# Kernel tuning notes

Measured on AMD Instinct MI355X. Metric: run time of the kernel, lower is better.

## Reference

```python
"""Hybrid streaming-encoder residual block with Hymba-style parallel head groups.

Inputs:
  x : (BATCH, SEQ, D_MODEL) residual stream
  p : (DEPTH, BATCH, SEQ, 256) per-layer input embeddings
  plus all learned weights (see setup_inputs).
Output: (BATCH, SEQ, D_MODEL).

Per layer i:
  h  = rmsnorm(x)
  z  = h @ W_in  (columns partitioned: MLA q-latent | MLA kv-latent | MLA rope key | diff q | diff k | diff v)
  x += concat[MLA heads (8 x 64), differential-attention heads (4 x 128)] @ W_out
  x += W_down( silu(causal_dwconv3(h2 W_gate)) * (h2 W_up) ),  h2 = rmsnorm(x)
  x += sigmoid(rmsnorm(x) W_pg) * (p[i] W_pp)
All attention uses the block-causal chunk mask (CHUNK frames per chunk).
"""
import math
import jax
import jax.numpy as jnp
from jax import lax

D_MODEL = 1024
BATCH = 4
SEQ = 8192
DEPTH = 1

CHUNK = 64
Q_BLOCK = 128
PLE_DIM = 256
EPS = 1e-6
NEG_INF = -1e30

MLA_HEADS = 8
MLA_Q_RANK = 256
MLA_KV_RANK = 128
MLA_NOPE = 64
MLA_ROPE = 32
MLA_QK = MLA_NOPE + MLA_ROPE
MLA_V = 64
ROPE_THETA = 10000.0

DIFF_HEADS = 4
DIFF_QK = 64
DIFF_V = 2 * DIFF_QK

MIX_WIDTH = MLA_HEADS * MLA_V + DIFF_HEADS * DIFF_V

NUM_BUCKETS = 32
MAX_DISTANCE = 1024

D_FF = 2816
CONV_WIDTH = 3

OFF_Q_LAT = 0
OFF_KV_LAT = OFF_Q_LAT + MLA_Q_RANK
OFF_K_ROPE = OFF_KV_LAT + MLA_KV_RANK
OFF_DIFF_Q = OFF_K_ROPE + MLA_ROPE
OFF_DIFF_K = OFF_DIFF_Q + DIFF_HEADS * 2 * DIFF_QK
OFF_DIFF_V = OFF_DIFF_K + DIFF_HEADS * 2 * DIFF_QK
IN_COLS = OFF_DIFF_V + DIFF_HEADS * DIFF_V


def lambda_init(layer):
    return 0.8 - 0.6 * math.exp(-0.3 * layer)


def rms_norm(x, g):
    xf = x.astype(jnp.float32)
    y = xf * lax.rsqrt(jnp.mean(xf * xf, axis=-1, keepdims=True) + EPS)
    return (y * g.astype(jnp.float32)).astype(x.dtype)


def apply_rope(t, pos):
    half = t.shape[-1] // 2
    inv_freq = ROPE_THETA ** (-jnp.arange(half, dtype=jnp.float32) / half)
    ang = pos.astype(jnp.float32)[:, None] * inv_freq[None, :]
    cos = jnp.cos(ang)[None, :, None, :].astype(t.dtype)
    sin = jnp.sin(ang)[None, :, None, :].astype(t.dtype)
    t1, t2 = t[..., :half], t[..., half:]
    return jnp.concatenate([t1 * cos - t2 * sin, t2 * cos + t1 * sin], axis=-1)


def t5_bucket(rel):
    nb = NUM_BUCKETS // 2
    max_exact = nb // 2
    sign_off = (rel > 0).astype(jnp.int32) * nb
    n = jnp.abs(rel)
    nf = jnp.maximum(n, 1).astype(jnp.float32)
    large = max_exact + (jnp.log(nf / max_exact) / math.log(MAX_DISTANCE / max_exact)
                         * (nb - max_exact)).astype(jnp.int32)
    large = jnp.minimum(large, nb - 1)
    return sign_off + jnp.where(n < max_exact, n, large)


def block_indices(blk, seq):
    q_idx = blk * Q_BLOCK + jnp.arange(Q_BLOCK, dtype=jnp.int32)
    k_idx = jnp.arange(seq, dtype=jnp.int32)
    return q_idx, k_idx


def chunk_allowed(q_idx, k_idx):
    return (k_idx[None, :] // CHUNK) <= (q_idx[:, None] // CHUNK)


def to_blocks(t):
    b, s, h, d = t.shape
    return t.reshape(b, s // Q_BLOCK, Q_BLOCK, h, d).transpose(1, 0, 3, 2, 4)


def from_blocks(t):
    n, b, h, qb, d = t.shape
    return t.transpose(1, 0, 3, 2, 4).reshape(b, n * qb, h, d)


def mla_group(q_lat, kv_lat, k_rope, pos, q_lat_g, w_uq, kv_lat_g, w_ukv, q_g, k_g):
    b, s, _ = q_lat.shape
    q = (rms_norm(q_lat, q_lat_g) @ w_uq).reshape(b, s, MLA_HEADS, MLA_QK)
    kv = (rms_norm(kv_lat, kv_lat_g) @ w_ukv).reshape(b, s, MLA_HEADS, MLA_NOPE + MLA_V)
    k_nope, v = kv[..., :MLA_NOPE], kv[..., MLA_NOPE:]
    k_r = jnp.broadcast_to(k_rope[:, :, None, :], (b, s, MLA_HEADS, MLA_ROPE))
    k = jnp.concatenate([k_nope, k_r], axis=-1)
    q = rms_norm(q, q_g)
    k = rms_norm(k, k_g)
    q = jnp.concatenate([q[..., :MLA_NOPE], apply_rope(q[..., MLA_NOPE:], pos)], axis=-1)
    k = jnp.concatenate([k[..., :MLA_NOPE], apply_rope(k[..., MLA_NOPE:], pos)], axis=-1)
    k_t = k.transpose(0, 2, 1, 3)
    v_t = v.transpose(0, 2, 1, 3)
    scale = MLA_QK ** -0.5

    def one_block(args):
        qb, blk = args
        q_idx, k_idx = block_indices(blk, s)
        allowed = chunk_allowed(q_idx, k_idx)
        logits = jnp.einsum('bhqd,bhkd->bhqk', qb, k_t).astype(jnp.float32) * scale
        logits = jnp.where(allowed[None, None], logits, NEG_INF)
        probs = jax.nn.softmax(logits, axis=-1).astype(v_t.dtype)
        return jnp.einsum('bhqk,bhkd->bhqd', probs, v_t)

    o = lax.map(one_block, (to_blocks(q), jnp.arange(s // Q_BLOCK, dtype=jnp.int32)))
    return from_blocks(o).reshape(b, s, MLA_HEADS * MLA_V)


def diff_group(dq, dk, dv, q_g, k_g, lq1, lk1, lq2, lk2, out_g, rel_bias, lam_init):
    b, s, _ = dq.shape
    q = rms_norm(dq.reshape(b, s, DIFF_HEADS, 2, DIFF_QK), q_g)
    k = rms_norm(dk.reshape(b, s, DIFF_HEADS, 2, DIFF_QK), k_g)
    k_t = k.transpose(0, 2, 3, 1, 4)
    v_t = dv.reshape(b, s, DIFF_HEADS, DIFF_V).transpose(0, 2, 1, 3)
    f32 = jnp.float32
    lam = (jnp.exp(jnp.sum(lq1.astype(f32) * lk1.astype(f32)))
           - jnp.exp(jnp.sum(lq2.astype(f32) * lk2.astype(f32))) + lam_init)
    scale = DIFF_QK ** -0.5
    table = rel_bias.astype(f32)

    def one_block(args):
        qb, blk = args
        qb = qb.reshape(b, DIFF_HEADS, Q_BLOCK, 2, DIFF_QK)
        q_idx, k_idx = block_indices(blk, s)
        allowed = chunk_allowed(q_idx, k_idx)
        bias = table[t5_bucket(k_idx[None, :] - q_idx[:, None])].transpose(2, 0, 1)
        logits = jnp.einsum('bhqmd,bhmkd->bhmqk', qb, k_t).astype(f32) * scale
        logits = logits + bias[None, :, None]
        logits = jnp.where(allowed[None, None, None], logits, NEG_INF)
        probs = jax.nn.softmax(logits, axis=-1)
        attn = (probs[:, :, 0] - lam * probs[:, :, 1]).astype(v_t.dtype)
        return jnp.einsum('bhqk,bhkd->bhqd', attn, v_t)

    qf = q.reshape(b, s, DIFF_HEADS, 2 * DIFF_QK)
    o = lax.map(one_block, (to_blocks(qf), jnp.arange(s // Q_BLOCK, dtype=jnp.int32)))
    o = rms_norm(from_blocks(o), out_g) * (1.0 - lam_init)
    return o.reshape(b, s, DIFF_HEADS * DIFF_V)


def conv_ffn(h, w_gate, w_up, conv_w, conv_b, w_down):
    s = h.shape[1]
    g = h @ w_gate
    gp = jnp.pad(g, ((0, 0), (CONV_WIDTH - 1, 0), (0, 0)))
    conv = conv_b
    for j in range(CONV_WIDTH):
        conv = conv + gp[:, j:j + s, :] * conv_w[j]
    return (jax.nn.silu(conv) * (h @ w_up)) @ w_down


def setup_inputs(seed: int = 0) -> dict:
    key = jax.random.key(seed)
    ks = jax.random.split(key, 28)
    f32 = jnp.float32

    def nrm(k, shape, scale):
        return jax.random.normal(k, shape, dtype=f32) * scale

    def gain(k, shape):
        return 1.0 + 0.1 * jax.random.normal(k, shape, dtype=f32)

    return {
        'x': nrm(ks[0], (BATCH, SEQ, D_MODEL), 1.0),
        'p': nrm(ks[1], (DEPTH, BATCH, SEQ, PLE_DIM), 1.0),
        'attn_norm_g': gain(ks[2], (DEPTH, D_MODEL)),
        'w_in': nrm(ks[3], (DEPTH, D_MODEL, IN_COLS), D_MODEL ** -0.5),
        'q_lat_norm_g': gain(ks[4], (DEPTH, MLA_Q_RANK)),
        'w_uq': nrm(ks[5], (DEPTH, MLA_Q_RANK, MLA_HEADS * MLA_QK), MLA_Q_RANK ** -0.5),
        'kv_lat_norm_g': gain(ks[6], (DEPTH, MLA_KV_RANK)),
        'w_ukv': nrm(ks[7], (DEPTH, MLA_KV_RANK, MLA_HEADS * (MLA_NOPE + MLA_V)), MLA_KV_RANK ** -0.5),
        'mla_q_norm_g': gain(ks[8], (DEPTH, MLA_QK)),
        'mla_k_norm_g': gain(ks[9], (DEPTH, MLA_QK)),
        'diff_q_norm_g': gain(ks[10], (DEPTH, DIFF_QK)),
        'diff_k_norm_g': gain(ks[11], (DEPTH, DIFF_QK)),
        'lambda_q1': nrm(ks[12], (DEPTH, DIFF_QK), 0.1),
        'lambda_k1': nrm(ks[13], (DEPTH, DIFF_QK), 0.1),
        'lambda_q2': nrm(ks[14], (DEPTH, DIFF_QK), 0.1),
        'lambda_k2': nrm(ks[15], (DEPTH, DIFF_QK), 0.1),
        'diff_out_norm_g': gain(ks[16], (DEPTH, DIFF_V)),
        'rel_bias': nrm(ks[17], (NUM_BUCKETS, DIFF_HEADS), 0.5),
        'w_out': nrm(ks[18], (DEPTH, MIX_WIDTH, D_MODEL), MIX_WIDTH ** -0.5),
        'ffn_norm_g': gain(ks[19], (DEPTH, D_MODEL)),
        'w_gate': nrm(ks[20], (DEPTH, D_MODEL, D_FF), D_MODEL ** -0.5),
        'w_up': nrm(ks[21], (DEPTH, D_MODEL, D_FF), D_MODEL ** -0.5),
        'conv_w': nrm(ks[22], (DEPTH, CONV_WIDTH, D_FF), CONV_WIDTH ** -0.5),
        'conv_b': nrm(ks[23], (DEPTH, D_FF), 0.02),
        'w_down': nrm(ks[24], (DEPTH, D_FF, D_MODEL), D_FF ** -0.5),
        'ple_norm_g': gain(ks[25], (DEPTH, D_MODEL)),
        'w_ple_gate': nrm(ks[26], (DEPTH, D_MODEL, D_MODEL), D_MODEL ** -0.5),
        'w_ple_proj': nrm(ks[27], (DEPTH, PLE_DIM, D_MODEL), PLE_DIM ** -0.5),
    }


def reference(x, p, attn_norm_g, w_in, q_lat_norm_g, w_uq, kv_lat_norm_g, w_ukv,
              mla_q_norm_g, mla_k_norm_g, diff_q_norm_g, diff_k_norm_g,
              lambda_q1, lambda_k1, lambda_q2, lambda_k2, diff_out_norm_g, rel_bias,
              w_out, ffn_norm_g, w_gate, w_up, conv_w, conv_b, w_down,
              ple_norm_g, w_ple_gate, w_ple_proj):
    s = x.shape[1]
    pos = jnp.arange(s, dtype=jnp.int32)
    for i in range(DEPTH):
        h = rms_norm(x, attn_norm_g[i])
        z = h @ w_in[i]
        y_mla = mla_group(z[..., OFF_Q_LAT:OFF_KV_LAT], z[..., OFF_KV_LAT:OFF_K_ROPE],
                          z[..., OFF_K_ROPE:OFF_DIFF_Q], pos,
                          q_lat_norm_g[i], w_uq[i], kv_lat_norm_g[i], w_ukv[i],
                          mla_q_norm_g[i], mla_k_norm_g[i])
        y_diff = diff_group(z[..., OFF_DIFF_Q:OFF_DIFF_K], z[..., OFF_DIFF_K:OFF_DIFF_V],
                            z[..., OFF_DIFF_V:IN_COLS],
                            diff_q_norm_g[i], diff_k_norm_g[i],
                            lambda_q1[i], lambda_k1[i], lambda_q2[i], lambda_k2[i],
                            diff_out_norm_g[i], rel_bias, lambda_init(i))
        x = x + jnp.concatenate([y_mla, y_diff], axis=-1) @ w_out[i]
        x = x + conv_ffn(rms_norm(x, ffn_norm_g[i]), w_gate[i], w_up[i], conv_w[i], conv_b[i], w_down[i])
        gate = jax.nn.sigmoid(rms_norm(x, ple_norm_g[i]) @ w_ple_gate[i])
        x = x + gate * (p[i] @ w_ple_proj[i])
    return x
```

## Files before the change

kernel.hip:

```cpp
#include <hip/hip_runtime.h>
#include <cstdio>
#include <cstdint>
#include <cmath>

#define LAS __attribute__((address_space(3)))
#define GAS __attribute__((address_space(1)))
typedef unsigned short bf16_t;
typedef short bf16x8 __attribute__((ext_vector_type(8)));
typedef short s16x4 __attribute__((ext_vector_type(4)));
typedef float f32x2 __attribute__((ext_vector_type(2)));
typedef float f32x4 __attribute__((ext_vector_type(4)));
typedef float f32x16 __attribute__((ext_vector_type(16)));
typedef unsigned u32x2 __attribute__((ext_vector_type(2)));
typedef unsigned u32x4 __attribute__((ext_vector_type(4)));
typedef __bf16 bf16x2_t __attribute__((ext_vector_type(2)));

constexpr int D_MODEL = 1024, BATCH = 4, SEQ = 8192, PLE_DIM = 256, T_TOK = BATCH * SEQ;
constexpr int D_FF = 2816;
constexpr int OFF_Q_LAT = 0, OFF_KV_LAT = 256, OFF_K_ROPE = 384, OFF_DIFF_Q = 416, OFF_DIFF_K = 928, OFF_DIFF_V = 1440, IN_COLS = 1952;
constexpr float EPS = 1e-6f;
constexpr float LOG2E = 1.4426950408889634f;
constexpr int ZLD = 1024;
constexpr int Z_DQ = 512;
__host__ __device__ __forceinline__ size_t kimg(int nch, int bh, int t, int c, int r) { return ((((size_t)bh * (SEQ / 64) + t) * nch + c) * 64 + r) * 8; }
__host__ __device__ __forceinline__ size_t vimg(int nd, int bh, int t, int d0, int ks, int r16, int col) { return ((((size_t)bh * (SEQ / 64) + t) * nd + d0) * 4 + ks) * 512 + r16 * 32 + col; }

__device__ __forceinline__ unsigned cvtpk(float lo, float hi) { f32x2 v = {lo, hi}; bf16x2_t b = __builtin_convertvector(v, bf16x2_t); return __builtin_bit_cast(unsigned, b); }
__device__ __forceinline__ float bf2f(short h) { return __uint_as_float(((unsigned)(unsigned short)h) << 16); }
__device__ __forceinline__ float bflo(unsigned w) { return __uint_as_float(w << 16); }
__device__ __forceinline__ float bfhi(unsigned w) { return __uint_as_float(w & 0xffff0000u); }

namespace pg8 {
constexpr int BM = 256, BK = 64, HALF = 128, HTB = HALF * BK * 2, STAGE_BYTES = 8 * HTB, NXCD = 8, WGM = 8;
__host__ __device__ __forceinline__ int lds_byte(int r, int c) { const int st = (r >> 4) * 2 + (c >> 5), rr = r & 15, cc = c & 31, ob = rr * 64 + cc * 2; return st * 1024 + (ob ^ (((ob >> 9) & 1) << 5)); }
__host__ __device__ __forceinline__ void stage_rc(int b, int& R, int& C) { const int st = b / 1024, sb = b % 1024, swz = sb ^ (((sb >> 9) & 1) << 5); R = (st >> 1) * 16 + swz / 64; C = (st & 1) * 32 + (swz % 64) / 2; }
__host__ __device__ __forceinline__ int perm32(int rho) { const int n = rho >> 4, i = rho & 15; return 8 * (i >> 2) + 4 * n + (i & 3); }

struct Unit { int pm, pn; };
struct Gemm { const bf16_t* A; const bf16_t* Bt; int M, N, K, lda; };

struct StaticOrder {
    int nM, nN, nwg, G, c;
    __host__ __device__ void init(int M, int N, int G_, int c_) { nM = M / BM; nN = N / BM; nwg = nM * nN; G = G_; c = c_; }
    __host__ __device__ bool next(int i, Unit& u) const {
        const long L = (long)i * G + c; if (L >= nwg) return false;
        int wgid = (int)L; { const int q = nwg / NXCD, r = nwg % NXCD, xcd = wgid % NXCD, off = wgid / NXCD; wgid = (xcd < r ? xcd * (q + 1) : r * (q + 1) + (xcd - r) * q) + off; }
        const int nig = WGM * nN, gid = wgid / nig, fm = gid * WGM, gsz = (nM - fm) < WGM ? (nM - fm) : WGM;
        u.pm = fm + ((wgid % nig) % gsz); u.pn = (wgid % nig) / gsz; return true;
    }
};

template <class Epi, class Sched>
__device__ __forceinline__ void gemm_phase(LAS unsigned char* lds, const Gemm g, const Sched& S, const Epi& E) {
    const int tid = threadIdx.x, wid = __builtin_amdgcn_readfirstlane(tid >> 6), lane = tid & 63, wr = wid >> 2, wc = wid & 3, fr = lane & 15, fq = lane >> 4;
    const int K = g.K, nt = K / BK, lda = g.lda;
    unsigned voffA[2], voffB[2];
#pragma unroll
    for (int i = 0; i < 2; ++i) { int R, C; stage_rc(tid * 16 + i * 8192, R, C); const int Rb = (R & ~31) + perm32(R & 31);
        voffA[i] = (unsigned)(R * lda + C) * 2u; voffB[i] = (unsigned)(Rb * K + C) * 2u; }
    const size_t kstep = (size_t)(BK * 2);
    const size_t hstepA = (size_t)HALF * lda * 2, hstepB = (size_t)HALF * K * 2;
    const size_t tstepA = 2 * hstepA, tstepB = 2 * hstepB;
    const unsigned ldsw = (unsigned)wid * 1024u;
    const int aoff = lds_byte(wr * 64 + fr, fq * 8), boff = lds_byte(wc * 32 + fr, fq * 8);
#define PG8_SA(b, h) (((b) * 2 + (h)) * HTB)
#define PG8_SB(b, h) ((4 + (b) * 2 + (h)) * HTB)
#define PG8_STAGE(bufoff, gbase, voff) do { _Pragma("unroll") for (int _i = 0; _i < 2; ++_i) \
        __builtin_amdgcn_global_load_lds((const unsigned*)((const char*)(gbase) + (voff)[_i]), (LAS unsigned*)(lds + (bufoff) + ldsw + _i * 8192), 16, 0, 0); } while (0)
#define PG8_LDA(dst, b, h) do { _Pragma("unroll") for (int m = 0; m < 4; ++m) _Pragma("unroll") for (int k = 0; k < 2; ++k) dst[m][k] = *(const LAS bf16x8*)(lds + PG8_SA(b, h) + aoff + m * 2048 + k * 1024); } while (0)
#define PG8_LDB(dst, b, h) do { _Pragma("unroll") for (int n = 0; n < 2; ++n) _Pragma("unroll") for (int k = 0; k < 2; ++k) dst[n][k] = *(const LAS bf16x8*)(lds + PG8_SB(b, h) + boff + n * 2048 + k * 1024); } while (0)
#define PG8_MMA(ai, bj, At, Bt) do { __builtin_amdgcn_s_setprio(1); _Pragma("unroll") for (int m = 0; m < 4; ++m) _Pragma("unroll") for (int n = 0; n < 2; ++n) _Pragma("unroll") for (int k = 0; k < 2; ++k) \
        acc[ai][bj][m][n] = __builtin_amdgcn_mfma_f32_16x16x32_bf16(Bt[n][k], At[m][k], acc[ai][bj][m][n], 0, 0, 0); __builtin_amdgcn_s_setprio(0); } while (0)
#define PG8_WAIT_V(n) asm volatile("s_waitcnt vmcnt(" #n ")" ::: "memory")
#define PG8_WAIT_L(n) asm volatile("s_waitcnt lgkmcnt(" #n ")" ::: "memory")
#define PG8_BAR __builtin_amdgcn_s_barrier()
#define PG8_SCHED __builtin_amdgcn_sched_barrier(0)
    Unit cur, nxt; int ui = 0;
    if (!S.next(0, cur)) return;
    f32x4 acc[2][2][4][2];
#pragma unroll
    for (int a = 0; a < 2; ++a)
#pragma unroll
        for (int b = 0; b < 2; ++b)
#pragma unroll
            for (int m = 0; m < 4; ++m)
#pragma unroll
                for (int n = 0; n < 2; ++n) acc[a][b][m][n] = (f32x4){0.f, 0.f, 0.f, 0.f};
    bf16x8 At[4][2], B0[2][2], B1[2][2];
    const char* cA = (const char*)g.A + (size_t)cur.pm * tstepA; const char* cB = (const char*)g.Bt + (size_t)cur.pn * tstepB;
    PG8_STAGE(PG8_SB(0, 0), cB, voffB); PG8_STAGE(PG8_SB(0, 1), cB + hstepB, voffB); PG8_STAGE(PG8_SA(0, 0), cA, voffA); PG8_STAGE(PG8_SA(0, 1), cA + hstepA, voffA);
    if (wr == 1) PG8_BAR;
    PG8_WAIT_V(2); PG8_BAR;
    PG8_STAGE(PG8_SB(1, 0), cB + kstep, voffB); PG8_STAGE(PG8_SA(1, 0), cA + kstep, voffA); PG8_STAGE(PG8_SB(1, 1), cB + hstepB + kstep, voffB);
    PG8_WAIT_V(6); PG8_BAR;
    for (;;) {
        const bool has_next = S.next(ui + 1, nxt);
        const char* nA = has_next ? (const char*)g.A + (size_t)nxt.pm * tstepA : cA; const char* nB = has_next ? (const char*)g.Bt + (size_t)nxt.pn * tstepB : cB;
#pragma unroll 1
        for (int t = 0; t < nt; t += 2) {
            const bool last = (t == nt - 2);
            const char* a1 = cA + (size_t)(t + 1) * kstep;
            const char* a2 = last ? nA : cA + (size_t)(t + 2) * kstep; const char* b2 = last ? nB : cB + (size_t)(t + 2) * kstep;
            const char* a3 = a2 + kstep; const char* b3 = b2 + kstep;
            PG8_LDB(B0, 0, 0); PG8_LDB(B1, 0, 1); PG8_SCHED; PG8_LDA(At, 0, 0); PG8_STAGE(PG8_SA(1, 1), a1 + hstepA, voffA);
            PG8_WAIT_V(8); PG8_WAIT_L(0); PG8_BAR; PG8_MMA(0, 0, At, B0); PG8_MMA(0, 1, At, B1); PG8_BAR; PG8_SCHED;
            PG8_LDA(At, 0, 1); PG8_STAGE(PG8_SB(0, 0), b2, voffB); PG8_STAGE(PG8_SB(0, 1), b2 + hstepB, voffB); PG8_STAGE(PG8_SA(0, 0), a2, voffA);
            PG8_WAIT_V(8); PG8_WAIT_L(0); PG8_BAR; PG8_MMA(1, 0, At, B0); PG8_MMA(1, 1, At, B1); PG8_BAR; PG8_SCHED;
            PG8_LDB(B0, 1, 0); PG8_LDB(B1, 1, 1); PG8_SCHED; PG8_LDA(At, 1, 0); PG8_STAGE(PG8_SA(0, 1), a2 + hstepA, voffA);
            PG8_WAIT_V(8); PG8_WAIT_L(0); PG8_BAR; PG8_MMA(0, 0, At, B0); PG8_MMA(0, 1, At, B1); PG8_BAR; PG8_SCHED;
            PG8_LDA(At, 1, 1); PG8_STAGE(PG8_SB(1, 0), b3, voffB); PG8_STAGE(PG8_SB(1, 1), b3 + hstepB, voffB); PG8_STAGE(PG8_SA(1, 0), a3, voffA);
            PG8_WAIT_V(8); PG8_WAIT_L(0); PG8_BAR; PG8_MMA(1, 0, At, B0); PG8_MMA(1, 1, At, B1); PG8_BAR; PG8_SCHED;
        }
        if (wr == 0) PG8_BAR;
        E(acc, cur, wr, wc, fr, fq);
        if (!has_next) break;
#pragma unroll
        for (int a = 0; a < 2; ++a)
#pragma unroll
            for (int b = 0; b < 2; ++b)
#pragma unroll
                for (int m = 0; m < 4; ++m)
#pragma unroll
                    for (int n = 0; n < 2; ++n) acc[a][b][m][n] = (f32x4){0.f, 0.f, 0.f, 0.f};
        cur = nxt; cA = nA; cB = nB; ++ui;
        if (wr == 1) PG8_BAR;
    }
    PG8_WAIT_V(0);
    PG8_BAR;
#undef PG8_SA
#undef PG8_SB
#undef PG8_STAGE
#undef PG8_LDA
#undef PG8_LDB
#undef PG8_MMA
#undef PG8_WAIT_V
#undef PG8_WAIT_L
#undef PG8_BAR
#undef PG8_SCHED
}
}

constexpr int NWAVES_C = 8;
typedef f32x4 AccT[2][2][4][2];
__device__ __forceinline__ u32x4 pack8(const f32x4 a, const f32x4 b) { u32x4 w; w.x = cvtpk(a[0], a[1]); w.y = cvtpk(a[2], a[3]); w.z = cvtpk(b[0], b[1]); w.w = cvtpk(b[2], b[3]); return w; }
__device__ __forceinline__ float sq4(const f32x4 a) { return (a[0] * a[0] + a[1] * a[1]) + (a[2] * a[2] + a[3] * a[3]); }
__device__ __forceinline__ float red_fq(float s) { s += __shfl_xor(s, 16); s += __shfl_xor(s, 32); return s; }

struct EpiIn {
    bf16_t* Z; bf16_t* DKI; bf16_t* DVI; float* SSQ; float* SSKV; float* KRR; float* KRSS; const float* rope; const float* gdq; const float* gdk; const float* gmk;
    __device__ __forceinline__ void operator()(const AccT& acc, const pg8::Unit& u, int wr, int wc, int fr, int fq) const {
        const int pn = u.pn, row0 = u.pm * 256 + wr * 64 + fr;
        if (pn >= 6) {
#pragma unroll
            for (int ai = 0; ai < 2; ++ai)
#pragma unroll
                for (int m = 0; m < 4; ++m) { const int row = row0 + ai * 128 + m * 16, b = row >> 13, sq = row & (SEQ - 1);
#pragma unroll
                    for (int bj = 0; bj < 2; ++bj) { const int p = (pn - 6) * 256 + bj * 128 + wc * 32 + 8 * fq;
                        *(u32x4*)(DVI + vimg(4, b * 4 + (p >> 7), sq >> 6, (p & 127) >> 5, (sq & 63) >> 4, sq & 15, p & 31)) = pack8(acc[ai][bj][m][0], acc[ai][bj][m][1]); } }
        } else if (pn == 0) {
#pragma unroll
            for (int ai = 0; ai < 2; ++ai)
#pragma unroll
                for (int m = 0; m < 4; ++m) { const int row = row0 + ai * 128 + m * 16; bf16_t* rp = Z + (size_t)row * ZLD + pn * 256 + wc * 32 + 8 * fq; float s = 0.f;
#pragma unroll
                    for (int bj = 0; bj < 2; ++bj) { *(u32x4*)(rp + bj * 128) = pack8(acc[ai][bj][m][0], acc[ai][bj][m][1]); s += sq4(acc[ai][bj][m][0]) + sq4(acc[ai][bj][m][1]); }
                    if (pn == 0) { s = red_fq(s); if (fq == 0) SSQ[(size_t)row * 4 + wc] = s; } }
        } else if (pn == 1) {
#pragma unroll
            for (int ai = 0; ai < 2; ++ai)
#pragma unroll
                for (int m = 0; m < 4; ++m) { const int row = row0 + ai * 128 + m * 16;
                    *(u32x4*)(Z + (size_t)row * ZLD + 256 + wc * 32 + 8 * fq) = pack8(acc[ai][0][m][0], acc[ai][0][m][1]);
                    float s = red_fq(sq4(acc[ai][0][m][0]) + sq4(acc[ai][0][m][1])); if (fq == 0) SSKV[(size_t)row * 4 + wc] = s;
                    if (wc == 0) {
                        const f32x4 v0 = acc[ai][1][m][0], v1 = acc[ai][1][m][1];
                        float ss = red_fq(sq4(v0) + sq4(v1)); if (fq == 0) KRSS[row] = ss;
                        const f32x4 g0 = *(const f32x4*)(gmk + 64 + 8 * fq), g1 = *(const f32x4*)(gmk + 64 + 8 * fq + 4);
                        const f32x4 a0 = v0 * g0, a1 = v1 * g1;
                        f32x4 b0, b1;
#pragma unroll
                        for (int e = 0; e < 4; ++e) { b0[e] = __shfl_xor(a0[e], 32); b1[e] = __shfl_xor(a1[e], 32); }
                        const int pos = row & (SEQ - 1); const float* rp = rope + (size_t)pos * 32 + 8 * (fq & 1);
                        const f32x4 c0 = *(const f32x4*)(rp), c1 = *(const f32x4*)(rp + 4), s0 = *(const f32x4*)(rp + 16), s1 = *(const f32x4*)(rp + 20);
                        f32x4 o0, o1;
                        if (fq < 2) { o0 = a0 * c0 - b0 * s0; o1 = a1 * c1 - b1 * s1; } else { o0 = a0 * c0 + b0 * s0; o1 = a1 * c1 + b1 * s1; }
                        *(f32x4*)(KRR + (size_t)row * 32 + 8 * fq) = o0; *(f32x4*)(KRR + (size_t)row * 32 + 8 * fq + 4) = o1;
                    } }
        } else {
            const bool isq = pn < 4; const float* g = isq ? gdq : gdk; const float sc = isq ? 0.125f * LOG2E : 1.0f;
            const int G = 4 * ((pn - 2) & 1) + wc; const int colb = Z_DQ + 64 * G + 8 * fq;
            f32x4 gg[2][2];
#pragma unroll
            for (int bj = 0; bj < 2; ++bj) { gg[bj][0] = *(const f32x4*)(g + 32 * bj + 8 * fq) * sc; gg[bj][1] = *(const f32x4*)(g + 32 * bj + 8 * fq + 4) * sc; }
#pragma unroll
            for (int ai = 0; ai < 2; ++ai)
#pragma unroll
                for (int m = 0; m < 4; ++m) { const int row = row0 + ai * 128 + m * 16;
                    float s = (sq4(acc[ai][0][m][0]) + sq4(acc[ai][0][m][1])) + (sq4(acc[ai][1][m][0]) + sq4(acc[ai][1][m][1])); s = red_fq(s);
                    const float r = rsqrtf(s * (1.0f / 64.0f) + EPS);
#pragma unroll
                    for (int bj = 0; bj < 2; ++bj) { const u32x4 w = pack8(acc[ai][bj][m][0] * gg[bj][0] * r, acc[ai][bj][m][1] * gg[bj][1] * r);
                        if (isq) *(u32x4*)(Z + (size_t)row * ZLD + colb + 32 * bj) = w;
                        else *(u32x4*)(DKI + kimg(8, (row >> 13) * 8 + G, (row & (SEQ - 1)) >> 6, 4 * bj + fq, row & 63)) = w; } }
        }
    }
};

template <bool KV> struct EpiUp {
    bf16_t* QR; bf16_t* KM; bf16_t* VM; const float* SSQ; const float* SSKV; const float* KRR; const float* KRSS; const float* gmk;
    __device__ __forceinline__ void operator()(const AccT& acc, const pg8::Unit& u, int wr, int wc, int fr, int fq) const {
        const int pn = u.pn, row0 = u.pm * 256 + wr * 64 + fr;
        if (!KV || pn >= 2) {
            const float* SSp = KV ? SSKV : SSQ; const float inv = KV ? (1.0f / 128.0f) : (1.0f / 256.0f);
#pragma unroll
            for (int ai = 0; ai < 2; ++ai)
#pragma unroll
                for (int m = 0; m < 4; ++m) { const int row = row0 + ai * 128 + m * 16;
                    const f32x4 s4 = *(const f32x4*)(SSp + (size_t)row * 4); const float r = rsqrtf(((s4[0] + s4[1]) + (s4[2] + s4[3])) * inv + EPS);
#pragma unroll
                    for (int bj = 0; bj < 2; ++bj) { const u32x4 w = pack8(acc[ai][bj][m][0] * r, acc[ai][bj][m][1] * r);
                        if (!KV) *(u32x4*)(QR + (size_t)row * 768 + pn * 256 + bj * 128 + wc * 32 + 8 * fq) = w;
                        else { const int p = (pn - 2) * 256 + bj * 128 + wc * 32 + 8 * fq, sq = row & (SEQ - 1);
                            *(u32x4*)(VM + vimg(2, (row >> 13) * 8 + (p >> 6), sq >> 6, (p & 63) >> 5, (sq & 63) >> 4, sq & 15, p & 31)) = w; } }
                    if (m & 1) asm volatile("" ::: "memory"); }
        } else {
            const int hh = 4 * pn + wc;
            f32x4 gg[2][2];
#pragma unroll
            for (int bj = 0; bj < 2; ++bj) { gg[bj][0] = *(const f32x4*)(gmk + 32 * bj + 8 * fq); gg[bj][1] = *(const f32x4*)(gmk + 32 * bj + 8 * fq + 4); }
#pragma unroll
            for (int ai = 0; ai < 2; ++ai)
#pragma unroll
                for (int m = 0; m < 4; ++m) { const int row = row0 + ai * 128 + m * 16;
                    const f32x4 s4 = *(const f32x4*)(SSKV + (size_t)row * 4); const float r = rsqrtf(((s4[0] + s4[1]) + (s4[2] + s4[3])) * (1.0f / 128.0f) + EPS);
                    float s = (sq4(acc[ai][0][m][0]) + sq4(acc[ai][0][m][1])) + (sq4(acc[ai][1][m][0]) + sq4(acc[ai][1][m][1]));
                    s = red_fq(s) * (r * r);
                    const float rk = rsqrtf((s + KRSS[row]) * (1.0f / 96.0f) + EPS), rr = r * rk;
                    const int bhk = (row >> 13) * 8 + hh, tk = (row & (SEQ - 1)) >> 6, rwk = row & 63;
#pragma unroll
                    for (int bj = 0; bj < 2; ++bj) *(u32x4*)(KM + kimg(12, bhk, tk, 4 * bj + fq, rwk)) = pack8(acc[ai][bj][m][0] * gg[bj][0] * rr, acc[ai][bj][m][1] * gg[bj][1] * rr);
                    const f32x4 k0 = *(const f32x4*)(KRR + (size_t)row * 32 + 8 * fq), k1 = *(const f32x4*)(KRR + (size_t)row * 32 + 8 * fq + 4);
                    *(u32x4*)(KM + kimg(12, bhk, tk, 8 + fq, rwk)) = pack8(k0 * rk, k1 * rk);
                    asm volatile("" ::: "memory"); }
        }
    }
};

template <bool XI_BF16> struct EpiRes {
    const void* xi; bf16_t* XB; float* SS;
    __device__ __forceinline__ void operator()(const AccT& acc, const pg8::Unit& u, int wr, int wc, int fr, int fq) const {
        const int row0 = u.pm * 256 + wr * 64 + fr, col0 = u.pn * 256 + wc * 32 + 8 * fq;
#pragma unroll
        for (int ai = 0; ai < 2; ++ai) {
            u32x4 rb[4][2]; f32x4 rf[4][2][2];
#pragma unroll
            for (int m = 0; m < 4; ++m) { const size_t off = (size_t)(row0 + ai * 128 + m * 16) * D_MODEL + col0;
#pragma unroll
                for (int bj = 0; bj < 2; ++bj) {
                    if constexpr (XI_BF16) rb[m][bj] = *(const u32x4*)((const bf16_t*)xi + off + bj * 128);
                    else { rf[m][bj][0] = *(const f32x4*)((const float*)xi + off + bj * 128); rf[m][bj][1] = *(const f32x4*)((const float*)xi + off + bj * 128 + 4); } } }
#pragma unroll
            for (int m = 0; m < 4; ++m) { const int row = row0 + ai * 128 + m * 16; const size_t off = (size_t)row * D_MODEL + col0; float s = 0.f;
#pragma unroll
                for (int bj = 0; bj < 2; ++bj) { f32x4 a, b;
                    if constexpr (XI_BF16) { const u32x4 w = rb[m][bj]; a = (f32x4){bflo(w.x), bfhi(w.x), bflo(w.y), bfhi(w.y)}; b = (f32x4){bflo(w.z), bfhi(w.z), bflo(w.w), bfhi(w.w)}; }
                    else { a = rf[m][bj][0]; b = rf[m][bj][1]; }
                    a += acc[ai][bj][m][0]; b += acc[ai][bj][m][1];
                    *(u32x4*)(XB + off + bj * 128) = pack8(a, b); s += sq4(a) + sq4(b); }
                s = red_fq(s); if (fq == 0) SS[(size_t)row * 16 + u.pn * 4 + wc] = s; }
            asm volatile("" ::: "memory"); }
    }
};
__device__ __forceinline__ float rstd_from16(const float* SS, int row, int fq) {
    const f32x4 s4 = *(const f32x4*)(SS + (size_t)row * 16 + 4 * fq); const float s = red_fq((s4[0] + s4[1]) + (s4[2] + s4[3]));
    return rsqrtf(s * (1.0f / 1024.0f) + EPS);
}
struct EpiGate {
    bf16_t* Gt; const float* SS;
    __device__ __forceinline__ void operator()(const AccT& acc, const pg8::Unit& u, int wr, int wc, int fr, int fq) const {
        const int row0 = u.pm * 256 + wr * 64 + fr, col0 = u.pn * 256 + wc * 32 + 8 * fq;
#pragma unroll
        for (int ai = 0; ai < 2; ++ai)
#pragma unroll
            for (int m = 0; m < 4; ++m) { const int row = row0 + ai * 128 + m * 16; const float r = rstd_from16(SS, row, fq);
#pragma unroll
                for (int bj = 0; bj < 2; ++bj) *(u32x4*)(Gt + (size_t)row * D_FF + col0 + bj * 128) = pack8(acc[ai][bj][m][0] * r, acc[ai][bj][m][1] * r); }
    }
};
template <int CTRL> __device__ __forceinline__ unsigned dpp_ror(unsigned v) { return (unsigned)__builtin_amdgcn_mov_dpp((int)v, CTRL, 0xf, 0xf, false); }
struct EpiUpAct {
    const bf16_t* Gt; bf16_t* ACT; const float* SS; const float* cw; const float* cb;
    __device__ __forceinline__ void operator()(const AccT& acc, const pg8::Unit& u, int wr, int wc, int fr, int fq) const {
#pragma unroll
        for (int bj = 0; bj < 2; ++bj) { const int col = u.pn * 256 + bj * 128 + wc * 32 + 8 * fq;
            float w0[8], w1[8], w2[8], bb[8];
#pragma unroll
            for (int h = 0; h < 2; ++h) { const f32x4 a = *(const f32x4*)(cw + col + 4 * h), b = *(const f32x4*)(cw + D_FF + col + 4 * h), c = *(const f32x4*)(cw + 2 * D_FF + col + 4 * h), d = *(const f32x4*)(cb + col + 4 * h);
#pragma unroll
                for (int e = 0; e < 4; ++e) { w0[4 * h + e] = -LOG2E * a[e]; w1[4 * h + e] = -LOG2E * b[e]; w2[4 * h + e] = -LOG2E * c[e]; bb[4 * h + e] = -LOG2E * d[e]; } }
#pragma unroll
            for (int ai = 0; ai < 2; ++ai) { const int strip0 = u.pm * 256 + ai * 128 + wr * 64;
                const bool seq0 = (strip0 & (SEQ - 1)) == 0;
                u32x4 g[5];
                g[0] = (u32x4){0u, 0u, 0u, 0u};
                if (!seq0) g[0] = *(const u32x4*)(Gt + (size_t)(strip0 - 16 + fr) * D_FF + col);
#pragma unroll
                for (int m = 0; m < 4; ++m) g[m + 1] = *(const u32x4*)(Gt + (size_t)(strip0 + 16 * m + fr) * D_FF + col);
#pragma unroll
                for (int m = 0; m < 4; ++m) { const int row = strip0 + 16 * m + fr; const float r = rstd_from16(SS, row, fq) * (-0.6931471805599453f);
                    float uu[8]; { const f32x4 a = acc[ai][bj][m][0] * r, b = acc[ai][bj][m][1] * r;
#pragma unroll
                        for (int e = 0; e < 4; ++e) { uu[e] = a[e]; uu[4 + e] = b[e]; } }
                    float o[8];
#pragma unroll
                    for (int w = 0; w < 4; ++w) { const unsigned x2 = g[m + 1][w];
                        const unsigned x1 = (unsigned)__builtin_amdgcn_update_dpp((int)dpp_ror<0x121>(g[m][w]), (int)g[m + 1][w], 0x111, 0xf, 0xf, false);
                        const unsigned x0 = (unsigned)__builtin_amdgcn_update_dpp((int)dpp_ror<0x122>(g[m][w]), (int)g[m + 1][w], 0x112, 0xf, 0xf, false);
#pragma unroll
                        for (int hh = 0; hh < 2; ++hh) { const int e = 2 * w + hh; const float a0 = hh ? bfhi(x0) : bflo(x0), a1 = hh ? bfhi(x1) : bflo(x1), a2 = hh ? bfhi(x2) : bflo(x2);
                            const float t = bb[e] + w0[e] * a0 + w1[e] * a1 + w2[e] * a2;
                            o[e] = t * __builtin_amdgcn_rcpf(1.0f + __builtin_amdgcn_exp2f(t)) * uu[e]; } }
                    u32x4 wv; wv.x = cvtpk(o[0], o[1]); wv.y = cvtpk(o[2], o[3]); wv.z = cvtpk(o[4], o[5]); wv.w = cvtpk(o[6], o[7]);
                    *(u32x4*)(ACT + (size_t)row * D_FF + col) = wv; } } }
    }
};
struct EpiBf {
    bf16_t* O;
    __device__ __forceinline__ void operator()(const AccT& acc, const pg8::Unit& u, int wr, int wc, int fr, int fq) const {
        const int row0 = u.pm * 256 + wr * 64 + fr, col0 = u.pn * 256 + wc * 32 + 8 * fq;
#pragma unroll
        for (int ai = 0; ai < 2; ++ai)
#pragma unroll
            for (int m = 0; m < 4; ++m) { const size_t off = (size_t)(row0 + ai * 128 + m * 16) * D_MODEL + col0;
#pragma unroll
                for (int bj = 0; bj < 2; ++bj) *(u32x4*)(O + off + bj * 128) = pack8(acc[ai][bj][m][0], acc[ai][bj][m][1]); }
    }
};
struct EpiPle {
    float* xo; const bf16_t* X2; const bf16_t* PR; const float* SS;
    __device__ __forceinline__ void operator()(const AccT& acc, const pg8::Unit& u, int wr, int wc, int fr, int fq) const {
        const int row0 = u.pm * 256 + wr * 64 + fr, col0 = u.pn * 256 + wc * 32 + 8 * fq;
#pragma unroll
        for (int ai = 0; ai < 2; ++ai) {
            u32x4 xw[4][2], pq[4][2]; float rr[4];
#pragma unroll
            for (int m = 0; m < 4; ++m) { const int row = row0 + ai * 128 + m * 16; const size_t off = (size_t)row * D_MODEL + col0; rr[m] = rstd_from16(SS, row, fq);
#pragma unroll
                for (int bj = 0; bj < 2; ++bj) { xw[m][bj] = *(const u32x4*)(X2 + off + bj * 128); pq[m][bj] = *(const u32x4*)(PR + off + bj * 128); } }
#pragma unroll
            for (int m = 0; m < 4; ++m) { const size_t off = (size_t)(row0 + ai * 128 + m * 16) * D_MODEL + col0; const float r = rr[m];
#pragma unroll
                for (int bj = 0; bj < 2; ++bj) { const size_t o2 = off + bj * 128;
#pragma unroll
                    for (int n = 0; n < 2; ++n) { const unsigned x0 = n ? xw[m][bj].z : xw[m][bj].x, x1 = n ? xw[m][bj].w : xw[m][bj].y, q0 = n ? pq[m][bj].z : pq[m][bj].x, q1 = n ? pq[m][bj].w : pq[m][bj].y;
                        const f32x4 x2 = (f32x4){bflo(x0), bfhi(x0), bflo(x1), bfhi(x1)}, pr = (f32x4){bflo(q0), bfhi(q0), bflo(q1), bfhi(q1)}; const f32x4 gt = acc[ai][bj][m][n] * r; f32x4 o;
#pragma unroll
                        for (int e = 0; e < 4; ++e) o[e] = x2[e] + pr[e] * __builtin_amdgcn_rcpf(1.0f + __builtin_amdgcn_exp2f(-gt[e] * LOG2E));
                        *(f32x4*)(xo + o2 + 4 * n) = o; } } }
            asm volatile("" ::: "memory"); }
    }
};

struct IdleOrder {
    int base, ic, nidle, count, ncol;
    __device__ bool next(int i, pg8::Unit& u) const { const int v = ic + nidle * i; if (ic < 0 || v >= count) return false; const int w = base + v; u.pm = w / ncol; u.pn = w % ncol; return true; }
};
struct PanelOrder {
    int base, ic, per, count;
    __device__ bool next(int i, pg8::Unit& u) const { const int v = per * ic + i; if (i >= per || v >= count) return false; const int w = base + v; u.pm = w >> 2; u.pn = w & 3; return true; }
};
__device__ __forceinline__ void convert_p_rows(const float* p_in, bf16_t* PB, int row0, int nrows, int tid) {
    const size_t e0 = (size_t)row0 * PLE_DIM / 8, n8 = (size_t)nrows * PLE_DIM / 8;
    for (size_t i = tid; i < n8; i += 4 * NWAVES_C * 64) { f32x4 a[4], b[4];
#pragma unroll
        for (int q = 0; q < 4; ++q) { const size_t ii = i + (size_t)q * NWAVES_C * 64; if (ii < n8) { a[q] = *(const GAS f32x4*)(p_in + (e0 + ii) * 8); b[q] = *(const GAS f32x4*)(p_in + (e0 + ii) * 8 + 4); } }
#pragma unroll
        for (int q = 0; q < 4; ++q) { const size_t ii = i + (size_t)q * NWAVES_C * 64; if (ii < n8) *(GAS u32x4*)(PB + (e0 + ii) * 8) = pack8(a[q], b[q]); } }
    asm volatile("s_waitcnt vmcnt(0)" ::: "memory"); __syncthreads();
}

namespace attn {
__device__ __forceinline__ int crow(int r, int hi) { return (r & 3) + 8 * (r >> 2) + 4 * hi; }
__device__ __forceinline__ void glds16(const void* gbase, unsigned voff, unsigned lds_dst) { unsigned keep;
    asm volatile("s_mov_b32 %0, m0\n\ts_mov_b32 m0, %2\n\ts_nop 0\n\tglobal_load_lds_dwordx4 %1, %3\n\ts_mov_b32 m0, %0" : "=&s"(keep) : "v"(voff), "s"(lds_dst), "s"(gbase) : "memory"); }
typedef LAS const char* lds_cptr;
__device__ __forceinline__ s16x4 vtr(lds_cptr p) { return __builtin_bit_cast(s16x4, __builtin_amdgcn_ds_read_tr16_b64_v4i16((LAS s16x4*)p)); }
#define AT_WAITBAR(N) asm volatile("s_waitcnt vmcnt(" #N ") lgkmcnt(0)\n\ts_barrier" ::: "memory")
#define AT_BAR() asm volatile("s_waitcnt lgkmcnt(0)\n\ts_barrier" ::: "memory")
#define AT_WAITBAR_NL(N) asm volatile("s_waitcnt vmcnt(" #N ")\n\ts_barrier" ::: "memory")

template <int NKS, int ND, int NKSL = 3> struct Cfg {
    static constexpr int KSLOT = NKS * 2048, VSLOT = ND * 4096, NCH = NKS * 2;
    static constexpr int LDS_K = 0, LDS_V = NKSL * KSLOT, LDS_WS = LDS_V + 3 * VSLOT, LDS_OST = LDS_WS + 2048, OSTW = ND * 2048, LDS_BIAS = LDS_OST + 8 * OSTW, LDS_END = LDS_BIAS + 4096;
    static constexpr int NKD = (NCH > 8) ? 2 : 1, NVD = (ND * 4) / 8, NDMA = NKD + NVD;
};
struct UnitP { const bf16_t* Q; int ldq; const bf16_t* K; int ldk; const bf16_t* V; int ldv; bf16_t* O; int ldo; int qb; long rowbase; const float* btab; const float* bound; const bf16_t* O1; bf16_t* Yc; const float* gout; const float* lamp; };

constexpr float THR = 8.0f;


template <int NKS, int ND, bool PV, bool QK> struct Ops {
    static constexpr int QCH = NKS / ND, B = (PV ? 4 : 0) + (QK ? 2 * QCH : 0), N = ND * B;
    static_assert(NKS % ND == 0, "k-steps split evenly over the d-blocks");
    __host__ __device__ static constexpr int kind(int i) { return (PV && (i % B) < 4) ? 0 : 1; }
    __host__ __device__ static constexpr int a(int i) { const int blk = i / B, j = i % B; return (PV && j < 4) ? blk : blk * QCH + (j - (PV ? 4 : 0)) / 2; }
    __host__ __device__ static constexpr int b(int i) { const int j = i % B; return (PV && j < 4) ? j : (j - (PV ? 4 : 0)) % 2; }
};
template <int NKS, int ND, bool PV, bool QK>
__device__ __forceinline__ void mfma_slot(f32x16 (&o)[ND], f32x16& p0, f32x16& p1, const u32x4 (&pw)[4], const bf16x8 (&qr)[NKS], const f32x16& negm, lds_cptr kp, lds_cptr vp) {
    typedef Ops<NKS, ND, PV, QK> OP;
    constexpr int AT_D = (ND >= 4) ? 6 : 8;
    s16x4 flo[AT_D], fhi[AT_D];
#define AT_LOAD(i) do { if (OP::kind(i) == 0) { flo[(i) % AT_D] = vtr(vp + OP::a(i) * 4096 + OP::b(i) * 1024); fhi[(i) % AT_D] = vtr(vp + OP::a(i) * 4096 + OP::b(i) * 1024 + 512); } \
        else { const bf16x8 kk_ = *(const LAS bf16x8*)(kp + OP::a(i) * 2048 + OP::b(i) * 512); flo[(i) % AT_D] = (s16x4){kk_[0], kk_[1], kk_[2], kk_[3]}; fhi[(i) % AT_D] = (s16x4){kk_[4], kk_[5], kk_[6], kk_[7]}; } } while (0)
#pragma unroll
    for (int i = 0; i < AT_D && i < OP::N; ++i) AT_LOAD(i);
    __builtin_amdgcn_sched_barrier(0);
#pragma unroll
    for (int i = 0; i < OP::N; ++i) {
        const s16x4 lo = flo[i % AT_D], hh = fhi[i % AT_D];
        const bf16x8 f = (bf16x8){lo[0], lo[1], lo[2], lo[3], hh[0], hh[1], hh[2], hh[3]};
        if (OP::kind(i) == 0) o[OP::a(i)] = __builtin_amdgcn_mfma_f32_32x32x16_bf16(__builtin_bit_cast(bf16x8, pw[OP::b(i)]), f, o[OP::a(i)], 0, 0, 0);
        else if (OP::b(i) == 0) p0 = (OP::a(i) == 0) ? __builtin_amdgcn_mfma_f32_32x32x16_bf16(f, qr[0], negm, 0, 0, 0) : __builtin_amdgcn_mfma_f32_32x32x16_bf16(f, qr[OP::a(i)], p0, 0, 0, 0);
        else p1 = (OP::a(i) == 0) ? __builtin_amdgcn_mfma_f32_32x32x16_bf16(f, qr[0], negm, 0, 0, 0) : __builtin_amdgcn_mfma_f32_32x32x16_bf16(f, qr[OP::a(i)], p1, 0, 0, 0);
        if (i + AT_D < OP::N) AT_LOAD(i + AT_D);
        __builtin_amdgcn_sched_barrier(0);
    }

#undef AT_LOAD
}

template <int NKS, int ND, bool MLA>
__device__ __forceinline__ void attn_unit(const UnitP& P, LAS unsigned char* lds, const float* __restrict__ rope, const float* __restrict__ gq) {
    typedef Cfg<NKS, ND> C;
    int tid = threadIdx.x; asm volatile("" : "+v"(tid));
    const int lane = tid & 63, r32 = lane & 31, hi = lane >> 5; const int wid = __builtin_amdgcn_readfirstlane(tid >> 6);
    const int grp = wid >> 2, q0 = P.qb * 256, NT = 4 * P.qb + 4, tmax = 4 * P.qb + (wid >> 1);
    bf16x8 qr[NKS];
    { const bf16_t* Qw = P.Q + (size_t)(P.rowbase + q0 + wid * 32 + r32) * P.ldq + hi * 8;
      if constexpr (MLA) {
        float qf[NKS][8]; float ss = 0.f;
#pragma unroll
        for (int d0 = 0; d0 < NKS; ++d0) { const bf16x8 raw = *(const bf16x8*)(Qw + d0 * 16);
#pragma unroll
            for (int j = 0; j < 8; ++j) { qf[d0][j] = bf2f(raw[j]); ss += qf[d0][j] * qf[d0][j]; } }
        ss += __shfl_xor(ss, 32);
        const float r = rsqrtf(ss * (1.0f / 96.0f) + EPS);
#pragma unroll
        for (int d0 = 0; d0 < NKS; ++d0) { const f32x4 g0 = *(const f32x4*)(gq + 16 * d0 + 8 * hi), g1 = *(const f32x4*)(gq + 16 * d0 + 8 * hi + 4);
#pragma unroll
            for (int j = 0; j < 4; ++j) { qf[d0][j] *= r * g0[j]; qf[d0][4 + j] *= r * g1[j]; } }
        const int pos = q0 + wid * 32 + r32; const float* rp = rope + (size_t)pos * 32 + 8 * hi;
        const f32x4 c0 = *(const f32x4*)rp, c1 = *(const f32x4*)(rp + 4), s0 = *(const f32x4*)(rp + 16), s1 = *(const f32x4*)(rp + 20);
#pragma unroll
        for (int j = 0; j < 8; ++j) { const float c = j < 4 ? c0[j & 3] : c1[j & 3], s = j < 4 ? s0[j & 3] : s1[j & 3]; const float a = qf[4][j], b = qf[5][j]; qf[4][j] = a * c - b * s; qf[5][j] = b * c + a * s; }
        const float sc = 0.10206207261596577f * LOG2E;
#pragma unroll
        for (int d0 = 0; d0 < NKS; ++d0) { u32x4 w; w.x = cvtpk(qf[d0][0] * sc, qf[d0][1] * sc); w.y = cvtpk(qf[d0][2] * sc, qf[d0][3] * sc); w.z = cvtpk(qf[d0][4] * sc, qf[d0][5] * sc); w.w = cvtpk(qf[d0][6] * sc, qf[d0][7] * sc);
            qr[d0] = __builtin_bit_cast(bf16x8, w); }
      } else {
#pragma unroll
        for (int d0 = 0; d0 < NKS; ++d0) qr[d0] = *(const bf16x8*)(Qw + d0 * 16);
      } }
    LAS float* wsf = (LAS float*)(lds + C::LDS_WS) + wid * 64;
    const bool fixed_ref = __builtin_amdgcn_readfirstlane(__float_as_int(*P.bound)) < __float_as_int(64.0f) && *P.bound >= 0.f;
    if constexpr (!MLA) { LAS float* tb = (LAS float*)(lds + C::LDS_BIAS); tb[tid] = P.btab[tid]; tb[tid + 512] = P.btab[tid + 512]; }
    asm volatile("s_waitcnt vmcnt(0)" ::: "memory");
    const unsigned lds0 = (unsigned)(size_t)lds;
    const bf16_t* kbase = P.K; const bf16_t* vbase = P.V;
    const unsigned koff0 = (unsigned)(wid * 1024 + lane * 16), koff1 = (unsigned)((8 + (wid & 3)) * 1024 + lane * 16);
    const unsigned kdst0 = lds0 + C::LDS_K + wid * 1024, kdst1 = lds0 + C::LDS_K + (8 + (wid & 3)) * 1024;
    const unsigned voff0 = (unsigned)(wid * 1024 + lane * 16), voff1 = voff0 + 8192u;
    const unsigned vdst0 = lds0 + C::LDS_V + wid * 1024, vdst1 = vdst0 + 8192;
    const size_t ktile = (size_t)C::KSLOT / 2, vtile = (size_t)C::VSLOT / 2;
#define DMA_K(t, slotoff) do { const bf16_t* kb_ = kbase + (size_t)(t) * ktile; glds16(kb_, koff0, (unsigned)__builtin_amdgcn_readfirstlane(kdst0 + (slotoff))); \
        if constexpr (C::NKD == 2) { if (grp == 0) glds16(kb_, koff1, (unsigned)__builtin_amdgcn_readfirstlane(kdst1 + (slotoff))); } } while (0)
#define DMA_V(t, slotoff) do { const bf16_t* vb_ = vbase + (size_t)(t) * vtile; glds16(vb_, voff0, (unsigned)__builtin_amdgcn_readfirstlane(vdst0 + (slotoff))); \
        if constexpr (C::NVD == 2) glds16(vb_, voff1, (unsigned)__builtin_amdgcn_readfirstlane(vdst1 + (slotoff))); } while (0)
    const lds_cptr kp0 = (lds_cptr)lds + C::LDS_K + hi * 1024 + r32 * 16;
    const lds_cptr vp0 = (lds_cptr)lds + C::LDS_V + ((lane >> 4) & 1) * 32 + (lane & 3) * 8 + (4 * hi + ((lane & 15) >> 2)) * 64;
    DMA_K(0, 0); DMA_K(1, C::KSLOT); DMA_V(0, 0);
    static_assert(C::NDMA == 3, "three LDS-DMA pieces per wave per tile");
    if (C::NKD == 2 && grp == 1) { AT_WAITBAR(2); } else { AT_WAITBAR(3); }
    float mhat = 0.f, l_reg = 0.f; f32x16 o[ND]; f32x16 negm = f32x16{}; f32x16 p0 = f32x16{}, p1 = f32x16{}; u32x4 pw[4];
#pragma unroll
    for (int d = 0; d < ND; ++d) o[d] = f32x16{};
#pragma unroll
    for (int k = 0; k < 4; ++k) pw[k] = (u32x4){0u, 0u, 0u, 0u};
#if defined(PROBE_MFMA2)
    f32x16 od_[ND], dp0_ = f32x16{}, dp1_ = f32x16{};
#pragma unroll
    for (int d = 0; d < ND; ++d) od_[d] = f32x16{};
#endif
    int ks0 = 0, ks1 = C::KSLOT, ks2 = 2 * C::KSLOT;
    int vsm = 2 * C::VSLOT, vs0 = 0, vs1 = C::VSLOT;
    if (grp == 1) AT_BAR();
    for (int t = 0; t <= NT; ++t) {
        const bool gk = t + 2 < NT, gv = t + 1 < NT;
        { const bool do_pv = (t >= 1 && t - 1 <= tmax), do_qk = (t < NT && t <= tmax);
          const lds_cptr vp = vp0 + vsm, kp = kp0 + ks0;
          if (do_pv && do_qk) mfma_slot<NKS, ND, true, true>(o, p0, p1, pw, qr, negm, kp, vp);
          else if (do_qk) mfma_slot<NKS, ND, false, true>(o, p0, p1, pw, qr, negm, kp, vp);
          else if (do_pv) mfma_slot<NKS, ND, true, false>(o, p0, p1, pw, qr, negm, kp, vp); }
#if defined(PROBE_MFMA2)
        if constexpr (MLA) { const bool do_pv = (t >= 1 && t - 1 <= tmax), do_qk = (t < NT && t <= tmax); const lds_cptr vp = vp0 + vsm, kp = kp0 + ks0;
          if (do_pv && do_qk) { mfma_slot<NKS, ND, true, true>(od_, dp0_, dp1_, pw, qr, negm, kp, vp); asm volatile("" :: "v"(od_[0]), "v"(od_[1]), "v"(dp0_), "v"(dp1_)); } }
#endif
        if (t == NT) break;
        const int cnt = (gk ? C::NKD : 0) + (gv ? C::NVD : 0);
#define AT_CLOSE() do { if (cnt == 3) { AT_WAITBAR(3); } else if (cnt == 2) { AT_WAITBAR(2); } else if (cnt == 1) { AT_WAITBAR(1); } else { AT_WAITBAR(0); } } while (0)
        if (grp == 1) { AT_WAITBAR(0); } else AT_BAR();
        if (gk) DMA_K(t + 2, ks2);
        if (gv) DMA_V(t + 1, vs1);
        if (t <= tmax) {
            if constexpr (!MLA) {
                const int dmin = q0 + wid * 32 - 64 * t - 63;
                if (dmin < 559) { const LAS float* tb = (const LAS float*)(lds + C::LDS_BIAS) + (dmin + r32 + 63 + 63 - 4 * hi);
#pragma unroll
                    for (int r = 0; r < 16; ++r) { const int kk = (r & 3) + 8 * (r >> 2); p0[r] += tb[-kk]; p1[r] += tb[-kk - 32]; } }
            }
            if (!fixed_ref) {
            float a = fmaxf(fmaxf(p0[0], p0[1]), p1[0]), b = fmaxf(fmaxf(p0[2], p0[3]), p1[1]); a = fmaxf(fmaxf(a, p1[2]), p1[3]);
#pragma unroll
            for (int r = 4; r < 16; r += 4) { a = fmaxf(fmaxf(a, p0[r]), p0[r + 1]); b = fmaxf(fmaxf(b, p0[r + 2]), p0[r + 3]); a = fmaxf(fmaxf(a, p1[r]), p1[r + 1]); b = fmaxf(fmaxf(b, p1[r + 2]), p1[r + 3]); }
            float rm = fmaxf(a, b); { auto rr = __builtin_amdgcn_permlane32_swap(__float_as_uint(rm), __float_as_uint(rm), false, false); rm = fmaxf(__uint_as_float(rr[0]), __uint_as_float(rr[1])); }
            if (t == 0 || __any(rm > THR)) {
                const float dl = (t == 0) ? rm : fmaxf(rm, 0.f); mhat += dl;
#pragma unroll
                for (int r = 0; r < 16; ++r) { p0[r] -= dl; p1[r] -= dl; }
#pragma unroll
                for (int r = 0; r < 16; ++r) negm[r] = -mhat;
                if (t != 0) { const float f = __builtin_amdgcn_exp2f(-dl); l_reg *= f; if (hi == 0) wsf[r32] = f;
                    asm volatile("s_waitcnt lgkmcnt(0)" ::: "memory");
#pragma unroll
                    for (int r = 0; r < 16; ++r) { const float fr_ = wsf[crow(r, hi)];
#pragma unroll
                        for (int d = 0; d < ND; ++d) o[d][r] *= fr_; } }
            }
            }
            float sacc = 0.f;
#pragma unroll
            for (int r = 0; r < 16; ++r) { p0[r] = __builtin_amdgcn_exp2f(p0[r]); p1[r] = __builtin_amdgcn_exp2f(p1[r]); sacc += p0[r] + p1[r]; }
            l_reg += sacc;
#if defined(PROBE_SM2)
            if constexpr (MLA) { float dsum_ = 0.f;
#pragma unroll
                for (int r = 0; r < 16; ++r) { dsum_ += __builtin_amdgcn_exp2f(p0[r] - 1.0f) + __builtin_amdgcn_exp2f(p1[r] - 1.0f); }
                asm volatile("" :: "v"(dsum_)); }
#endif
            pw[0] = (u32x4){cvtpk(p0[0], p0[1]), cvtpk(p0[2], p0[3]), cvtpk(p0[4], p0[5]), cvtpk(p0[6], p0[7])};
            pw[1] = (u32x4){cvtpk(p0[8], p0[9]), cvtpk(p0[10], p0[11]), cvtpk(p0[12], p0[13]), cvtpk(p0[14], p0[15])};
            pw[2] = (u32x4){cvtpk(p1[0], p1[1]), cvtpk(p1[2], p1[3]), cvtpk(p1[4], p1[5]), cvtpk(p1[6], p1[7])};
            pw[3] = (u32x4){cvtpk(p1[8], p1[9]), cvtpk(p1[10], p1[11]), cvtpk(p1[12], p1[13]), cvtpk(p1[14], p1[15])};
        }
        if (grp == 0) AT_CLOSE(); else AT_BAR();
        { const int k_ = ks0; ks0 = ks1; ks1 = ks2; ks2 = k_; const int v_ = vsm; vsm = vs0; vs0 = vs1; vs1 = v_; }
    }
    if (grp == 0) AT_BAR();
    { auto rr = __builtin_amdgcn_permlane32_swap(__float_as_uint(l_reg), __float_as_uint(l_reg), false, false); l_reg = __uint_as_float(rr[0]) + __uint_as_float(rr[1]); }
    if (hi == 0) wsf[32 + r32] = l_reg;
    asm volatile("s_waitcnt lgkmcnt(0)" ::: "memory");
    { int le = lane; asm volatile("" : "+v"(le));
      const int r32e = le & 31, hie = le >> 5;
      LAS bf16_t* stg = (LAS bf16_t*)(lds + C::LDS_OST + wid * C::OSTW);
      constexpr int RW = ND * 32;
#pragma unroll
      for (int r = 0; r < 16; ++r) { const int orow = (r & 3) + 8 * (r >> 2); const float rl = __builtin_amdgcn_rcpf(wsf[32 + 4 * hie + orow]);
#pragma unroll
          for (int d0 = 0; d0 < ND; ++d0) { const unsigned w = cvtpk(o[d0][r] * rl, 0.f); stg[(4 * hie + r32e) + orow * RW + d0 * 32 + (RW - 1) * 4 * hie] = (bf16_t)(w & 0xffffu); } }
      asm volatile("s_waitcnt lgkmcnt(0)" ::: "memory");
      constexpr int CPR = ND * 4, RPI = 64 / CPR;
      const int rowl = le / CPR, ch = le % CPR;
      const LAS bf16_t* sp = stg + rowl * RW + ch * 8;
      bf16_t* Ow = P.O + (size_t)(P.rowbase + q0 + wid * 32 + rowl) * P.ldo + ch * 8;
      if (MLA || P.O1 == nullptr) {
#pragma unroll
          for (int i = 0; i < ND * 2; ++i) { const u32x4 v = *(const LAS u32x4*)(sp + i * RPI * RW); *(u32x4*)(Ow + (size_t)(i * RPI) * P.ldo) = v; }
      } else {
          const float lam = *P.lamp; const f32x4 g0 = *(const f32x4*)(P.gout + ch * 8) * 0.8f, g1 = *(const f32x4*)(P.gout + ch * 8 + 4) * 0.8f;
          const bf16_t* O1p = P.O1 + (size_t)(P.rowbase + q0 + wid * 32 + rowl) * 1024 + ch * 8; bf16_t* Yp = P.Yc + (size_t)(P.rowbase + q0 + wid * 32 + rowl) * 1024 + ch * 8;
#pragma unroll
          for (int i = 0; i < ND * 2; ++i) { const u32x4 v2 = *(const LAS u32x4*)(sp + i * RPI * RW); const u32x4 v1 = *(const u32x4*)(O1p + (size_t)(i * RPI) * 1024);
              f32x4 a = (f32x4){bflo(v1.x) - lam * bflo(v2.x), bfhi(v1.x) - lam * bfhi(v2.x), bflo(v1.y) - lam * bflo(v2.y), bfhi(v1.y) - lam * bfhi(v2.y)};
              f32x4 b = (f32x4){bflo(v1.z) - lam * bflo(v2.z), bfhi(v1.z) - lam * bfhi(v2.z), bflo(v1.w) - lam * bflo(v2.w), bfhi(v1.w) - lam * bfhi(v2.w)};
              float ss = sq4(a) + sq4(b); ss += __shfl_xor(ss, 1); ss += __shfl_xor(ss, 2); ss += __shfl_xor(ss, 4); ss += __shfl_xor(ss, 8);
              const float r = rsqrtf(ss * (1.0f / 128.0f) + EPS);
              *(u32x4*)(Yp + (size_t)(i * RPI) * 1024) = pack8(a * g0 * r, b * g1 * r); }
      } }
    AT_BAR();
#undef DMA_K
#undef DMA_V
#undef AT_CLOSE
}

template <int NKS, int ND, bool MLA>
__device__ __forceinline__ void attn_unit_iw(const UnitP& P, LAS unsigned char* lds, const float* __restrict__ rope, const float* __restrict__ gq) {
    typedef Cfg<NKS, ND, 4> C;
    int tid = threadIdx.x; asm volatile("" : "+v"(tid));
    const int lane = tid & 63, r32 = lane & 31, hi = lane >> 5; const int wid = __builtin_amdgcn_readfirstlane(tid >> 6);
    const int grp = wid >> 2, q0 = P.qb * 256, NT = 4 * P.qb + 4, tmax = 4 * P.qb + (wid >> 1);
    bf16x8 qr[NKS];
    { const bf16_t* Qw = P.Q + (size_t)(P.rowbase + q0 + wid * 32 + r32) * P.ldq + hi * 8;
      if constexpr (MLA) {
        float qf[NKS][8]; float ss = 0.f;
#pragma unroll
        for (int d0 = 0; d0 < NKS; ++d0) { const bf16x8 raw = *(const bf16x8*)(Qw + d0 * 16);
#pragma unroll
            for (int j = 0; j < 8; ++j) { qf[d0][j] = bf2f(raw[j]); ss += qf[d0][j] * qf[d0][j]; } }
        ss += __shfl_xor(ss, 32);
        const float r = rsqrtf(ss * (1.0f / 96.0f) + EPS);
#pragma unroll
        for (int d0 = 0; d0 < NKS; ++d0) { const f32x4 g0 = *(const f32x4*)(gq + 16 * d0 + 8 * hi), g1 = *(const f32x4*)(gq + 16 * d0 + 8 * hi + 4);
#pragma unroll
            for (int j = 0; j < 4; ++j) { qf[d0][j] *= r * g0[j]; qf[d0][4 + j] *= r * g1[j]; } }
        const int pos = q0 + wid * 32 + r32; const float* rp = rope + (size_t)pos * 32 + 8 * hi;
        const f32x4 c0 = *(const f32x4*)rp, c1 = *(const f32x4*)(rp + 4), s0 = *(const f32x4*)(rp + 16), s1 = *(const f32x4*)(rp + 20);
#pragma unroll
        for (int j = 0; j < 8; ++j) { const float c = j < 4 ? c0[j & 3] : c1[j & 3], s = j < 4 ? s0[j & 3] : s1[j & 3]; const float a = qf[4][j], b = qf[5][j]; qf[4][j] = a * c - b * s; qf[5][j] = b * c + a * s; }
        const float sc = 0.10206207261596577f * LOG2E;
#pragma unroll
        for (int d0 = 0; d0 < NKS; ++d0) { u32x4 w; w.x = cvtpk(qf[d0][0] * sc, qf[d0][1] * sc); w.y = cvtpk(qf[d0][2] * sc, qf[d0][3] * sc); w.z = cvtpk(qf[d0][4] * sc, qf[d0][5] * sc); w.w = cvtpk(qf[d0][6] * sc, qf[d0][7] * sc);
            qr[d0] = __builtin_bit_cast(bf16x8, w); }
      } else {
#pragma unroll
        for (int d0 = 0; d0 < NKS; ++d0) qr[d0] = *(const bf16x8*)(Qw + d0 * 16);
      } }
    LAS float* wsf = (LAS float*)(lds + C::LDS_WS) + wid * 64;
    const bool fixed_ref = __builtin_amdgcn_readfirstlane(__float_as_int(*P.bound)) < __float_as_int(64.0f) && *P.bound >= 0.f;
    if constexpr (!MLA) { LAS float* tb = (LAS float*)(lds + C::LDS_BIAS); tb[tid] = P.btab[tid]; tb[tid + 512] = P.btab[tid + 512]; }
    asm volatile("s_waitcnt vmcnt(0)" ::: "memory");
    const unsigned lds0 = (unsigned)(size_t)lds;
    const bf16_t* kbase = P.K; const bf16_t* vbase = P.V;
    const unsigned koff0 = (unsigned)(wid * 1024 + lane * 16), koff1 = (unsigned)((8 + (wid & 3)) * 1024 + lane * 16);
    const unsigned kdst0 = lds0 + C::LDS_K + wid * 1024, kdst1 = lds0 + C::LDS_K + (8 + (wid & 3)) * 1024;
    const unsigned voff0 = (unsigned)(wid * 1024 + lane * 16), voff1 = voff0 + 8192u;
    const unsigned vdst0 = lds0 + C::LDS_V + wid * 1024, vdst1 = vdst0 + 8192;
    const size_t ktile = (size_t)C::KSLOT / 2, vtile = (size_t)C::VSLOT / 2;
#define DMA_K(t, slotoff) do { const bf16_t* kb_ = kbase + (size_t)(t) * ktile; glds16(kb_, koff0, (unsigned)__builtin_amdgcn_readfirstlane(kdst0 + (slotoff))); \
        if constexpr (C::NKD == 2) glds16(kb_, koff1, (unsigned)__builtin_amdgcn_readfirstlane(kdst1 + (slotoff))); } while (0)
#define DMA_V(t, slotoff) do { const bf16_t* vb_ = vbase + (size_t)(t) * vtile; glds16(vb_, voff0, (unsigned)__builtin_amdgcn_readfirstlane(vdst0 + (slotoff))); \
        if constexpr (C::NVD == 2) glds16(vb_, voff1, (unsigned)__builtin_amdgcn_readfirstlane(vdst1 + (slotoff))); } while (0)
    const lds_cptr kp0 = (lds_cptr)lds + C::LDS_K + hi * 1024 + r32 * 16;
    const lds_cptr vp0 = (lds_cptr)lds + C::LDS_V + ((lane >> 4) & 1) * 32 + (lane & 3) * 8 + (4 * hi + ((lane & 15) >> 2)) * 64;
    DMA_K(0, 0); DMA_K(1, C::KSLOT); DMA_K(2, 2 * C::KSLOT); DMA_V(0, 0);
    static_assert(C::NDMA == 3, "three LDS-DMA pieces per wave per tile");
    AT_WAITBAR(3);
    float l_reg = 0.f; f32x16 o[ND]; f32x16 pA0, pA1, pB0, pB1; u32x4 pw[4];
#pragma unroll
    for (int d = 0; d < ND; ++d) o[d] = f32x16{};
#pragma unroll
    for (int k = 0; k < 4; ++k) pw[k] = (u32x4){0u, 0u, 0u, 0u};
    int ks0 = 0, ks1 = C::KSLOT, ks2 = 2 * C::KSLOT, ks3 = 3 * C::KSLOT;
    s16x4 flo[(ND >= 4) ? 6 : 8], fhi[(ND >= 4) ? 6 : 8];
    int vsm = 2 * C::VSLOT, vs0 = 0, vs1 = C::VSLOT;
    (void)grp; (void)fixed_ref; (void)wsf;
    constexpr int NQK = 2 * NKS, NPV = 4 * ND, NOPS = NQK + NPV, WD = 6;
    constexpr int FA = (32 + NQK - 1) / NQK, FP = (16 + NQK - 1) / NQK, FE = 32 / NPV;
    static_assert(32 % NPV == 0, "exps split evenly over the P.V gaps");
#define PE(P0_, P1_, e_) (((e_) < 16) ? P0_[(e_) & 15] : P1_[(e_) & 15])
#define W_LOAD(i_) do { if ((i_) < NQK) { const bf16x8 kk_ = *(const LAS bf16x8*)(kp_ + ((i_) / 2) * 2048 + ((i_) % 2) * 512); flo[(i_) % WD] = (s16x4){kk_[0], kk_[1], kk_[2], kk_[3]}; fhi[(i_) % WD] = (s16x4){kk_[4], kk_[5], kk_[6], kk_[7]}; } \
        else { flo[(i_) % WD] = vtr(vp_ + (((i_) - NQK) / 4) * 4096 + (((i_) - NQK) % 4) * 1024); fhi[(i_) % WD] = vtr(vp_ + (((i_) - NQK) / 4) * 4096 + (((i_) - NQK) % 4) * 1024 + 512); } } while (0)
#define W_FRAG(i_) ((bf16x8){flo[(i_) % WD][0], flo[(i_) % WD][1], flo[(i_) % WD][2], flo[(i_) % WD][3], fhi[(i_) % WD][0], fhi[(i_) % WD][1], fhi[(i_) % WD][2], fhi[(i_) % WD][3]})
#define ISSUE_DMA(t_) do { if ((t_) + 3 < NT) DMA_K((t_) + 3, ks3); if ((t_) + 1 < NT) DMA_V((t_) + 1, vs1); } while (0)
#define PREFILL(t_) do { if ((t_) + 1 <= tmax) { const lds_cptr kn_ = kp0 + ks1; _Pragma("unroll") for (int i = 0; i < WD; ++i) { const bf16x8 kk_ = *(const LAS bf16x8*)(kn_ + (i / 2) * 2048 + (i % 2) * 512); flo[i] = (s16x4){kk_[0], kk_[1], kk_[2], kk_[3]}; fhi[i] = (s16x4){kk_[4], kk_[5], kk_[6], kk_[7]}; } } } while (0)
#define BIAS(C0_, C1_, t_) do { if constexpr (!MLA) { const int dmin_ = q0 + wid * 32 - 64 * (t_) - 63; \
        if (dmin_ < 559) { const LAS float* tb_ = (const LAS float*)(lds + C::LDS_BIAS) + (dmin_ + r32 + 126 - 4 * hi); \
            _Pragma("unroll") for (int r = 0; r < 16; ++r) { const int kk_ = (r & 3) + 8 * (r >> 2); C0_[r] += tb_[-kk_]; C1_[r] += tb_[-kk_ - 32]; } } } } while (0)
#define SUMPACK_ALL(P0_, P1_) do { float sa_ = 0.f; _Pragma("unroll") for (int e = 0; e < 32; ++e) sa_ += PE(P0_, P1_, e); l_reg += sa_; \
        _Pragma("unroll") for (int w = 0; w < 16; ++w) pw[w / 4][w % 4] = cvtpk(PE(P0_, P1_, 2 * w), PE(P0_, P1_, 2 * w + 1)); } while (0)
#define STEP(C0_, C1_, P0_, P1_, t_) do { \
        const lds_cptr kp_ = kp0 + ks0, vp_ = vp0 + vsm; \
        __builtin_amdgcn_sched_barrier(0); \
        float sacc_ = 0.f; \
        _Pragma("unroll") for (int g = 0; g < NQK; ++g) { const bf16x8 f_ = W_FRAG(g); \
            if ((g & 1) == 0) C0_ = (g / 2 == 0) ? __builtin_amdgcn_mfma_f32_32x32x16_bf16(f_, qr[0], (f32x16){}, 0, 0, 0) : __builtin_amdgcn_mfma_f32_32x32x16_bf16(f_, qr[g / 2], C0_, 0, 0, 0); \
            else C1_ = (g / 2 == 0) ? __builtin_amdgcn_mfma_f32_32x32x16_bf16(f_, qr[0], (f32x16){}, 0, 0, 0) : __builtin_amdgcn_mfma_f32_32x32x16_bf16(f_, qr[g / 2], C1_, 0, 0, 0); \
            if (g + WD < NOPS) W_LOAD(g + WD); \
            _Pragma("unroll") for (int j = 0; j < FA; ++j) { if (g * FA + j < 32) sacc_ += PE(P0_, P1_, (g * FA + j) & 31); } \
            _Pragma("unroll") for (int j = 0; j < FP; ++j) { if (g * FP + j < 16) { unsigned pk_ = cvtpk(PE(P0_, P1_, (2 * (g * FP + j)) & 31), PE(P0_, P1_, (2 * (g * FP + j) + 1) & 31)); asm volatile("" : "+v"(pk_)); pw[((g * FP + j) & 15) / 4][(g * FP + j) % 4] = pk_; } } \
            asm volatile("" : "+v"(sacc_)); \
            if (g == 1) { if ((t_) + 3 < NT) DMA_K((t_) + 3, ks3); } \
            if (g == 5) { if ((t_) + 1 < NT) DMA_V((t_) + 1, vs1); } \
            __builtin_amdgcn_sched_barrier(0); } \
        l_reg += sacc_; \
        BIAS(C0_, C1_, t_); \
        __builtin_amdgcn_sched_barrier(0); \
        _Pragma("unroll") for (int h = 0; h < NPV; ++h) { const bf16x8 f_ = W_FRAG(NQK + h); \
            o[h / 4] = __builtin_amdgcn_mfma_f32_32x32x16_bf16(__builtin_bit_cast(bf16x8, pw[h % 4]), f_, o[h / 4], 0, 0, 0); \
            if (NQK + h + WD < NOPS) W_LOAD(NQK + h + WD); \
            _Pragma("unroll") for (int j = 0; j < FE; ++j) { if (h * FE + j < 16) C0_[(h * FE + j) & 15] = __builtin_amdgcn_exp2f(C0_[(h * FE + j) & 15]); else C1_[(h * FE + j) & 15] = __builtin_amdgcn_exp2f(C1_[(h * FE + j) & 15]); } \
            if (h * FE < 16) asm volatile("" : "+v"(C0_)); else asm volatile("" : "+v"(C1_)); \
            __builtin_amdgcn_sched_barrier(0); } \
        PREFILL(t_); \
    } while (0)
#define DRAIN(P0_, P1_) do { SUMPACK_ALL(P0_, P1_); f32x16 d0_ = f32x16{}, d1_ = f32x16{}; const f32x16 z_ = f32x16{}; mfma_slot<NKS, ND, true, false>(o, d0_, d1_, pw, qr, z_, kp0 + ks0, vp0 + vsm); } while (0)
#define AT_CLOSE(t_) do { const int cnt_ = (((t_) + 3 < NT) ? C::NKD : 0) + (((t_) + 1 < NT) ? C::NVD : 0); \
        if (cnt_ == 3) { AT_WAITBAR_NL(3); } else if (cnt_ == 2) { AT_WAITBAR_NL(2); } else if (cnt_ == 1) { AT_WAITBAR_NL(1); } else { AT_WAITBAR_NL(0); } } while (0)
#define ROTATE() do { const int k_ = ks0; ks0 = ks1; ks1 = ks2; ks2 = ks3; ks3 = k_; const int v_ = vsm; vsm = vs0; vs0 = vs1; vs1 = v_; } while (0)
#define SLOT(C0_, C1_, P0_, P1_, t_) do { if ((t_) <= tmax) { STEP(C0_, C1_, P0_, P1_, t_); } else { ISSUE_DMA(t_); if ((t_) == tmax + 1) { DRAIN(P0_, P1_); } } AT_CLOSE(t_); ROTATE(); } while (0)
    { ISSUE_DMA(0);
      const f32x16 z_ = f32x16{};
      mfma_slot<NKS, ND, false, true>(o, pA0, pA1, pw, qr, z_, kp0 + ks0, vp0 + vsm);
      BIAS(pA0, pA1, 0);
#pragma unroll
      for (int r = 0; r < 16; ++r) { pA0[r] = __builtin_amdgcn_exp2f(pA0[r]); pA1[r] = __builtin_amdgcn_exp2f(pA1[r]); }
      PREFILL(0);
      AT_CLOSE(0); ROTATE(); }
    int t = 1; const int tlast = tmax < NT - 1 ? tmax : NT - 1;
#pragma unroll 1
    for (; t + 1 <= tlast; t += 2) {
        STEP(pB0, pB1, pA0, pA1, t); AT_CLOSE(t); ROTATE();
        STEP(pA0, pA1, pB0, pB1, t + 1); AT_CLOSE(t + 1); ROTATE();
    }
    if (t <= tlast) { STEP(pB0, pB1, pA0, pA1, t); AT_CLOSE(t); ROTATE(); pA0 = pB0; pA1 = pB1; ++t; }
    if (t < NT) { ISSUE_DMA(t); DRAIN(pA0, pA1); AT_CLOSE(t); ROTATE(); ++t; }
#pragma unroll 1
    for (; t < NT; ++t) { ISSUE_DMA(t); AT_CLOSE(t); ROTATE(); }
    if (tmax == NT - 1) { DRAIN(pA0, pA1); }
#undef PE
#undef W_LOAD
#undef W_FRAG
#undef ISSUE_DMA
#undef PREFILL
#undef BIAS
#undef SUMPACK_ALL
#undef STEP
#undef DRAIN
#undef ROTATE
#undef SLOT
    { auto rr = __builtin_amdgcn_permlane32_swap(__float_as_uint(l_reg), __float_as_uint(l_reg), false, false); l_reg = __uint_as_float(rr[0]) + __uint_as_float(rr[1]); }
    if (hi == 0) wsf[32 + r32] = l_reg;
    asm volatile("s_waitcnt lgkmcnt(0)" ::: "memory");
    { int le = lane; asm volatile("" : "+v"(le));
      const int r32e = le & 31, hie = le >> 5;
      LAS bf16_t* stg = (LAS bf16_t*)(lds + C::LDS_OST + wid * C::OSTW);
      constexpr int RW = ND * 32;
#pragma unroll
      for (int r = 0; r < 16; ++r) { const int orow = (r & 3) + 8 * (r >> 2); const float rl = __builtin_amdgcn_rcpf(wsf[32 + 4 * hie + orow]);
#pragma unroll
          for (int d0 = 0; d0 < ND; ++d0) { const unsigned w = cvtpk(o[d0][r] * rl, 0.f); stg[(4 * hie + r32e) + orow * RW + d0 * 32 + (RW - 1) * 4 * hie] = (bf16_t)(w & 0xffffu); } }
      asm volatile("s_waitcnt lgkmcnt(0)" ::: "memory");
      constexpr int CPR = ND * 4, RPI = 64 / CPR;
      const int rowl = le / CPR, ch = le % CPR;
      const LAS bf16_t* sp = stg + rowl * RW + ch * 8;
      bf16_t* Ow = P.O + (size_t)(P.rowbase + q0 + wid * 32 + rowl) * P.ldo + ch * 8;
      if (MLA || P.O1 == nullptr) {
#pragma unroll
          for (int i = 0; i < ND * 2; ++i) { const u32x4 v = *(const LAS u32x4*)(sp + i * RPI * RW); *(u32x4*)(Ow + (size_t)(i * RPI) * P.ldo) = v; }
      } else {
          const float lam = *P.lamp; const f32x4 g0 = *(const f32x4*)(P.gout + ch * 8) * 0.8f, g1 = *(const f32x4*)(P.gout + ch * 8 + 4) * 0.8f;
          const bf16_t* O1p = P.O1 + (size_t)(P.rowbase + q0 + wid * 32 + rowl) * 1024 + ch * 8; bf16_t* Yp = P.Yc + (size_t)(P.rowbase + q0 + wid * 32 + rowl) * 1024 + ch * 8;
#pragma unroll
          for (int i = 0; i < ND * 2; ++i) { const u32x4 v2 = *(const LAS u32x4*)(sp + i * RPI * RW); const u32x4 v1 = *(const u32x4*)(O1p + (size_t)(i * RPI) * 1024);
              f32x4 a = (f32x4){bflo(v1.x) - lam * bflo(v2.x), bfhi(v1.x) - lam * bfhi(v2.x), bflo(v1.y) - lam * bflo(v2.y), bfhi(v1.y) - lam * bfhi(v2.y)};
              f32x4 b = (f32x4){bflo(v1.z) - lam * bflo(v2.z), bfhi(v1.z) - lam * bfhi(v2.z), bflo(v1.w) - lam * bflo(v2.w), bfhi(v1.w) - lam * bfhi(v2.w)};
              float ss = sq4(a) + sq4(b); ss += __shfl_xor(ss, 1); ss += __shfl_xor(ss, 2); ss += __shfl_xor(ss, 4); ss += __shfl_xor(ss, 8);
              const float r = rsqrtf(ss * (1.0f / 128.0f) + EPS);
              *(u32x4*)(Yp + (size_t)(i * RPI) * 1024) = pack8(a * g0 * r, b * g1 * r); }
      } }
    AT_BAR();
#undef DMA_K
#undef DMA_V
#undef AT_CLOSE
}

template <int NKS, int ND, bool MLA>
__device__ __forceinline__ void attn_unit_iw2(const UnitP& P, LAS unsigned char* lds, const float* __restrict__ rope, const float* __restrict__ gq) {
    typedef Cfg<NKS, ND, 4> C;
    int tid = threadIdx.x; asm volatile("" : "+v"(tid));
    const int lane = tid & 63, r32 = lane & 31, hi = lane >> 5; const int wid = __builtin_amdgcn_readfirstlane(tid >> 6);
    const int grp = wid >> 2, q0 = P.qb * 256, NT = 4 * P.qb + 4, tmax = 4 * P.qb + (wid >> 1);
    bf16x8 qr[NKS];
    { const bf16_t* Qw = P.Q + (size_t)(P.rowbase + q0 + wid * 32 + r32) * P.ldq + hi * 8;
      if constexpr (MLA) {
        float qf[NKS][8]; float ss = 0.f;
#pragma unroll
        for (int d0 = 0; d0 < NKS; ++d0) { const bf16x8 raw = *(const bf16x8*)(Qw + d0 * 16);
#pragma unroll
            for (int j = 0; j < 8; ++j) { qf[d0][j] = bf2f(raw[j]); ss += qf[d0][j] * qf[d0][j]; } }
        ss += __shfl_xor(ss, 32);
        const float r = rsqrtf(ss * (1.0f / 96.0f) + EPS);
#pragma unroll
        for (int d0 = 0; d0 < NKS; ++d0) { const f32x4 g0 = *(const f32x4*)(gq + 16 * d0 + 8 * hi), g1 = *(const f32x4*)(gq + 16 * d0 + 8 * hi + 4);
#pragma unroll
            for (int j = 0; j < 4; ++j) { qf[d0][j] *= r * g0[j]; qf[d0][4 + j] *= r * g1[j]; } }
        const int pos = q0 + wid * 32 + r32; const float* rp = rope + (size_t)pos * 32 + 8 * hi;
        const f32x4 c0 = *(const f32x4*)rp, c1 = *(const f32x4*)(rp + 4), s0 = *(const f32x4*)(rp + 16), s1 = *(const f32x4*)(rp + 20);
#pragma unroll
        for (int j = 0; j < 8; ++j) { const float c = j < 4 ? c0[j & 3] : c1[j & 3], s = j < 4 ? s0[j & 3] : s1[j & 3]; const float a = qf[4][j], b = qf[5][j]; qf[4][j] = a * c - b * s; qf[5][j] = b * c + a * s; }
        const float sc = 0.10206207261596577f * LOG2E;
#pragma unroll
        for (int d0 = 0; d0 < NKS; ++d0) { u32x4 w; w.x = cvtpk(qf[d0][0] * sc, qf[d0][1] * sc); w.y = cvtpk(qf[d0][2] * sc, qf[d0][3] * sc); w.z = cvtpk(qf[d0][4] * sc, qf[d0][5] * sc); w.w = cvtpk(qf[d0][6] * sc, qf[d0][7] * sc);
            qr[d0] = __builtin_bit_cast(bf16x8, w); }
      } else {
#pragma unroll
        for (int d0 = 0; d0 < NKS; ++d0) qr[d0] = *(const bf16x8*)(Qw + d0 * 16);
      } }
    LAS float* wsf = (LAS float*)(lds + C::LDS_WS) + wid * 64;
    const bool fixed_ref = __builtin_amdgcn_readfirstlane(__float_as_int(*P.bound)) < __float_as_int(64.0f) && *P.bound >= 0.f;
    if constexpr (!MLA) { LAS float* tb = (LAS float*)(lds + C::LDS_BIAS); tb[tid] = P.btab[tid]; tb[tid + 512] = P.btab[tid + 512]; }
    asm volatile("s_waitcnt vmcnt(0)" ::: "memory");
    const unsigned lds0 = (unsigned)(size_t)lds;
    const bf16_t* kbase = P.K; const bf16_t* vbase = P.V;
    const unsigned koff0 = (unsigned)(wid * 1024 + lane * 16), koff1 = (unsigned)((8 + (wid & 3)) * 1024 + lane * 16);
    const unsigned kdst0 = lds0 + C::LDS_K + wid * 1024, kdst1 = lds0 + C::LDS_K + (8 + (wid & 3)) * 1024;
    const unsigned voff0 = (unsigned)(wid * 1024 + lane * 16), voff1 = voff0 + 8192u;
    const unsigned vdst0 = lds0 + C::LDS_V + wid * 1024, vdst1 = vdst0 + 8192;
    const size_t ktile = (size_t)C::KSLOT / 2, vtile = (size_t)C::VSLOT / 2;
#define DMA_K(t, slotoff) do { const bf16_t* kb_ = kbase + (size_t)(t) * ktile; glds16(kb_, koff0, (unsigned)__builtin_amdgcn_readfirstlane(kdst0 + (slotoff))); \
        if constexpr (C::NKD == 2) glds16(kb_, koff1, (unsigned)__builtin_amdgcn_readfirstlane(kdst1 + (slotoff))); } while (0)
#define DMA_V(t, slotoff) do { const bf16_t* vb_ = vbase + (size_t)(t) * vtile; glds16(vb_, voff0, (unsigned)__builtin_amdgcn_readfirstlane(vdst0 + (slotoff))); \
        if constexpr (C::NVD == 2) glds16(vb_, voff1, (unsigned)__builtin_amdgcn_readfirstlane(vdst1 + (slotoff))); } while (0)
    const lds_cptr kp0 = (lds_cptr)lds + C::LDS_K + hi * 1024 + r32 * 16;
    const lds_cptr vp0 = (lds_cptr)lds + C::LDS_V + ((lane >> 4) & 1) * 32 + (lane & 3) * 8 + (4 * hi + ((lane & 15) >> 2)) * 64;
    DMA_K(0, 0); DMA_K(1, C::KSLOT); DMA_K(2, 2 * C::KSLOT); DMA_V(0, 0);
    static_assert(C::NDMA == 3, "three LDS-DMA pieces per wave per tile");
    AT_WAITBAR(3);
    float l_reg = 0.f; f32x16 o[ND]; f32x16 c0, c1; u32x4 pwc[4], pwn[4];
#pragma unroll
    for (int d = 0; d < ND; ++d) o[d] = f32x16{};
#pragma unroll
    for (int k = 0; k < 4; ++k) { pwc[k] = (u32x4){0u, 0u, 0u, 0u}; pwn[k] = (u32x4){0u, 0u, 0u, 0u}; }
    int ks0 = 0, ks1 = C::KSLOT, ks2 = 2 * C::KSLOT, ks3 = 3 * C::KSLOT;
    s16x4 flo[(ND >= 4) ? 6 : 8], fhi[(ND >= 4) ? 6 : 8];
    int vsm = 2 * C::VSLOT, vs0 = 0, vs1 = C::VSLOT;
    (void)grp; (void)fixed_ref; (void)wsf;
    constexpr int NQK = 2 * NKS, NPV = 4 * ND, NOPS = NQK + NPV, WD = 6;
    static_assert(NPV == 16, "one bf16 pack word per P.V gap");
#define CE(e_) (((e_) < 16) ? c0[(e_) & 15] : c1[(e_) & 15])
#define W_LOAD(i_) do { if ((i_) < NQK) { const bf16x8 kk_ = *(const LAS bf16x8*)(kp_ + ((i_) / 2) * 2048 + ((i_) % 2) * 512); flo[(i_) % WD] = (s16x4){kk_[0], kk_[1], kk_[2], kk_[3]}; fhi[(i_) % WD] = (s16x4){kk_[4], kk_[5], kk_[6], kk_[7]}; } \
        else { flo[(i_) % WD] = vtr(vp_ + (((i_) - NQK) / 4) * 4096 + (((i_) - NQK) % 4) * 1024); fhi[(i_) % WD] = vtr(vp_ + (((i_) - NQK) / 4) * 4096 + (((i_) - NQK) % 4) * 1024 + 512); } } while (0)
#define W_FRAG(i_) ((bf16x8){flo[(i_) % WD][0], flo[(i_) % WD][1], flo[(i_) % WD][2], flo[(i_) % WD][3], fhi[(i_) % WD][0], fhi[(i_) % WD][1], fhi[(i_) % WD][2], fhi[(i_) % WD][3]})
#define ISSUE_DMA(t_) do { if ((t_) + 3 < NT) DMA_K((t_) + 3, ks3); if ((t_) + 1 < NT) DMA_V((t_) + 1, vs1); } while (0)
#define PREFILL(t_) do { if ((t_) + 1 <= tmax) { const lds_cptr kn_ = kp0 + ks1; _Pragma("unroll") for (int i = 0; i < WD; ++i) { const bf16x8 kk_ = *(const LAS bf16x8*)(kn_ + (i / 2) * 2048 + (i % 2) * 512); flo[i] = (s16x4){kk_[0], kk_[1], kk_[2], kk_[3]}; fhi[i] = (s16x4){kk_[4], kk_[5], kk_[6], kk_[7]}; } } } while (0)
#define BIAS(t_) do { if constexpr (!MLA) { const int dmin_ = q0 + wid * 32 - 64 * (t_) - 63; \
        if (dmin_ < 559) { const LAS float* tb_ = (const LAS float*)(lds + C::LDS_BIAS) + (dmin_ + r32 + 126 - 4 * hi); \
            _Pragma("unroll") for (int r = 0; r < 16; ++r) { const int kk_ = (r & 3) + 8 * (r >> 2); c0[r] += tb_[-kk_]; c1[r] += tb_[-kk_ - 32]; } } } } while (0)
#define EXPW(w_) do { if ((w_) < 8) { c0[(2 * (w_)) & 15] = __builtin_amdgcn_exp2f(c0[(2 * (w_)) & 15]); c0[(2 * (w_) + 1) & 15] = __builtin_amdgcn_exp2f(c0[(2 * (w_) + 1) & 15]); } \
        else { c1[(2 * (w_)) & 15] = __builtin_amdgcn_exp2f(c1[(2 * (w_)) & 15]); c1[(2 * (w_) + 1) & 15] = __builtin_amdgcn_exp2f(c1[(2 * (w_) + 1) & 15]); } } while (0)
#define PACKW(PWN_, w_) do { const float a_ = CE(2 * (w_)), b_ = CE(2 * (w_) + 1); sacc_ += a_ + b_; PWN_[(w_) / 4][(w_) % 4] = cvtpk(a_, b_); } while (0)
#define STEP(t_, PWC_, PWN_) do { \
        const lds_cptr kp_ = kp0 + ks0, vp_ = vp0 + vsm; \
        __builtin_amdgcn_sched_barrier(0); \
        _Pragma("unroll") for (int g = 0; g < NQK; ++g) { const bf16x8 f_ = W_FRAG(g); \
            if ((g & 1) == 0) c0 = (g / 2 == 0) ? __builtin_amdgcn_mfma_f32_32x32x16_bf16(f_, qr[0], (f32x16){}, 0, 0, 0) : __builtin_amdgcn_mfma_f32_32x32x16_bf16(f_, qr[g / 2], c0, 0, 0, 0); \
            else c1 = (g / 2 == 0) ? __builtin_amdgcn_mfma_f32_32x32x16_bf16(f_, qr[0], (f32x16){}, 0, 0, 0) : __builtin_amdgcn_mfma_f32_32x32x16_bf16(f_, qr[g / 2], c1, 0, 0, 0); \
            if (g + WD < NOPS) W_LOAD(g + WD); \
            if (g == 1) { if ((t_) + 3 < NT) DMA_K((t_) + 3, ks3); } \
            if (g == 3) { if ((t_) + 1 < NT) DMA_V((t_) + 1, vs1); } \
            __builtin_amdgcn_sched_barrier(0); } \
        BIAS(t_); \
        __builtin_amdgcn_sched_barrier(0); \
        float sacc_ = 0.f; \
        _Pragma("unroll") for (int h = 0; h < NPV; ++h) { const bf16x8 f_ = W_FRAG(NQK + h); \
            o[h / 4] = __builtin_amdgcn_mfma_f32_32x32x16_bf16(__builtin_bit_cast(bf16x8, PWC_[h % 4]), f_, o[h / 4], 0, 0, 0); \
            if (NQK + h + WD < NOPS) W_LOAD(NQK + h + WD); \
            EXPW(h); if (h >= 1) PACKW(PWN_, h - 1); \
            asm volatile("" : "+v"(sacc_)); \
            __builtin_amdgcn_sched_barrier(0); } \
        PACKW(PWN_, 15); l_reg += sacc_; \
        PREFILL(t_); \
    } while (0)
#define DRAIN() do { f32x16 d0_ = f32x16{}, d1_ = f32x16{}; const f32x16 z_ = f32x16{}; mfma_slot<NKS, ND, true, false>(o, d0_, d1_, pwc, qr, z_, kp0 + ks0, vp0 + vsm); } while (0)
#define AT_CLOSE(t_) do { const int cnt_ = (((t_) + 3 < NT) ? C::NKD : 0) + (((t_) + 1 < NT) ? C::NVD : 0); \
        if (cnt_ == 3) { AT_WAITBAR_NL(3); } else if (cnt_ == 2) { AT_WAITBAR_NL(2); } else if (cnt_ == 1) { AT_WAITBAR_NL(1); } else { AT_WAITBAR_NL(0); } } while (0)
#define ROTATE() do { const int k_ = ks0; ks0 = ks1; ks1 = ks2; ks2 = ks3; ks3 = k_; const int v_ = vsm; vsm = vs0; vs0 = vs1; vs1 = v_; } while (0)
#define PW_ADVANCE() do { _Pragma("unroll") for (int k = 0; k < 4; ++k) pwc[k] = pwn[k]; } while (0)
    { ISSUE_DMA(0);
      const f32x16 z_ = f32x16{};
      mfma_slot<NKS, ND, false, true>(o, c0, c1, pwc, qr, z_, kp0 + ks0, vp0 + vsm);
      BIAS(0);
      float sacc_ = 0.f;
#pragma unroll
      for (int w = 0; w < 16; ++w) { EXPW(w); PACKW(pwc, w); }
      l_reg += sacc_;
      PREFILL(0);
      AT_CLOSE(0); ROTATE(); }
    int t = 1; const int tlast = tmax < NT - 1 ? tmax : NT - 1;
#pragma unroll 1
    for (; t + 1 <= tlast; t += 2) {
        STEP(t, pwc, pwn); AT_CLOSE(t); ROTATE();
        STEP(t + 1, pwn, pwc); AT_CLOSE(t + 1); ROTATE();
    }
    if (t <= tlast) { STEP(t, pwc, pwn); PW_ADVANCE(); AT_CLOSE(t); ROTATE(); ++t; }
    if (t < NT) { ISSUE_DMA(t); DRAIN(); AT_CLOSE(t); ROTATE(); ++t; }
#pragma unroll 1
    for (; t < NT; ++t) { ISSUE_DMA(t); AT_CLOSE(t); ROTATE(); }
    if (tmax == NT - 1) { DRAIN(); }
#undef CE
#undef W_LOAD
#undef W_FRAG
#undef ISSUE_DMA
#undef PREFILL
#undef BIAS
#undef EXPW
#undef PACKW
#undef STEP
#undef DRAIN
#undef ROTATE
#undef PW_ADVANCE
    { auto rr = __builtin_amdgcn_permlane32_swap(__float_as_uint(l_reg), __float_as_uint(l_reg), false, false); l_reg = __uint_as_float(rr[0]) + __uint_as_float(rr[1]); }
    if (hi == 0) wsf[32 + r32] = l_reg;
    asm volatile("s_waitcnt lgkmcnt(0)" ::: "memory");
    { int le = lane; asm volatile("" : "+v"(le));
      const int r32e = le & 31, hie = le >> 5;
      LAS bf16_t* stg = (LAS bf16_t*)(lds + C::LDS_OST + wid * C::OSTW);
      constexpr int RW = ND * 32;
#pragma unroll
      for (int r = 0; r < 16; ++r) { const int orow = (r & 3) + 8 * (r >> 2); const float rl = __builtin_amdgcn_rcpf(wsf[32 + 4 * hie + orow]);
#pragma unroll
          for (int d0 = 0; d0 < ND; ++d0) { const unsigned w = cvtpk(o[d0][r] * rl, 0.f); stg[(4 * hie + r32e) + orow * RW + d0 * 32 + (RW - 1) * 4 * hie] = (bf16_t)(w & 0xffffu); } }
      asm volatile("s_waitcnt lgkmcnt(0)" ::: "memory");
      constexpr int CPR = ND * 4, RPI = 64 / CPR;
      const int rowl = le / CPR, ch = le % CPR;
      const LAS bf16_t* sp = stg + rowl * RW + ch * 8;
      bf16_t* Ow = P.O + (size_t)(P.rowbase + q0 + wid * 32 + rowl) * P.ldo + ch * 8;
      if (MLA || P.O1 == nullptr) {
#pragma unroll
          for (int i = 0; i < ND * 2; ++i) { const u32x4 v = *(const LAS u32x4*)(sp + i * RPI * RW); *(u32x4*)(Ow + (size_t)(i * RPI) * P.ldo) = v; }
      } else {
          const float lam = *P.lamp; const f32x4 g0 = *(const f32x4*)(P.gout + ch * 8) * 0.8f, g1 = *(const f32x4*)(P.gout + ch * 8 + 4) * 0.8f;
          const bf16_t* O1p = P.O1 + (size_t)(P.rowbase + q0 + wid * 32 + rowl) * 1024 + ch * 8; bf16_t* Yp = P.Yc + (size_t)(P.rowbase + q0 + wid * 32 + rowl) * 1024 + ch * 8;
#pragma unroll
          for (int i = 0; i < ND * 2; ++i) { const u32x4 v2 = *(const LAS u32x4*)(sp + i * RPI * RW); const u32x4 v1 = *(const u32x4*)(O1p + (size_t)(i * RPI) * 1024);
              f32x4 a = (f32x4){bflo(v1.x) - lam * bflo(v2.x), bfhi(v1.x) - lam * bfhi(v2.x), bflo(v1.y) - lam * bflo(v2.y), bfhi(v1.y) - lam * bfhi(v2.y)};
              f32x4 b = (f32x4){bflo(v1.z) - lam * bflo(v2.z), bfhi(v1.z) - lam * bfhi(v2.z), bflo(v1.w) - lam * bflo(v2.w), bfhi(v1.w) - lam * bfhi(v2.w)};
              float ss = sq4(a) + sq4(b); ss += __shfl_xor(ss, 1); ss += __shfl_xor(ss, 2); ss += __shfl_xor(ss, 4); ss += __shfl_xor(ss, 8);
              const float r = rsqrtf(ss * (1.0f / 128.0f) + EPS);
              *(u32x4*)(Yp + (size_t)(i * RPI) * 1024) = pack8(a * g0 * r, b * g1 * r); }
      } }
    AT_BAR();
#undef DMA_K
#undef DMA_V
#undef AT_CLOSE
}
}

constexpr int NWAVES = 8;
#ifndef IW_MLA
#define IW_MLA 1
#endif
#ifndef IW_DIFF
#define IW_DIFF 1
#endif
constexpr int N_PHASES = 10;
#ifndef MK_N_LAUNCHES
#define MK_N_LAUNCHES 1
#endif
constexpr size_t MiB = 1u << 20;
constexpr size_t WS_CTL = 0, CTL_ZERO_BYTES = 64 * 1024;
constexpr size_t WS_WIN = 1 * MiB;
constexpr size_t WS_WUP = 5 * MiB;
constexpr size_t WS_WOUT = 7 * MiB;
constexpr size_t WS_WG = 9 * MiB;
constexpr size_t WS_WU = 15 * MiB;
constexpr size_t WS_WD = 21 * MiB;
constexpr size_t WS_WPG = 27 * MiB;
constexpr size_t WS_WPP = 29 * MiB;
constexpr size_t WS_ROPE = 30 * MiB;
constexpr size_t WS_BTAB = 31 * MiB;
constexpr size_t WS_SSQ = 32 * MiB;
constexpr size_t WS_SSKV = 33 * MiB;
constexpr size_t WS_KRSS = 34 * MiB;
constexpr size_t WS_KRR = 35 * MiB;
constexpr size_t WS_SS1 = 40 * MiB;
constexpr size_t WS_SS2 = 43 * MiB;
constexpr size_t WS_PB = 48 * MiB;
constexpr size_t WS_XN = 64 * MiB;
constexpr size_t WS_Z = 128 * MiB;
constexpr size_t WS_DKI = 192 * MiB;
constexpr size_t WS_DVI = 224 * MiB;
constexpr size_t WS_QR = 256 * MiB;
constexpr size_t WS_KM = 304 * MiB;
constexpr size_t WS_VM = 352 * MiB;
constexpr size_t WS_Y = 384 * MiB;
constexpr size_t WS_OD = 448 * MiB;
constexpr size_t WS_X1B = WS_XN;
constexpr size_t WS_G = 128 * MiB;
constexpr size_t WS_ACT = 304 * MiB;
constexpr size_t WS_X2B = 128 * MiB;
constexpr size_t WS_PR = 64 * MiB;
constexpr size_t WS_END = 512 * MiB;
constexpr int CW_BAR = 1024;
constexpr int RING_BYTES = 131072, LDS_BYTES = 155648, MISC_OFF = LDS_BYTES - 256;
static_assert(attn::Cfg<4, 4, 4>::LDS_END <= MISC_OFF && attn::Cfg<6, 2, 4>::LDS_END <= MISC_OFF && MISC_OFF + 256 <= 160 * 1024, "attention LDS map");

typedef GAS unsigned gu32;
#define VM_WAIT() asm volatile("s_waitcnt vmcnt(0)" ::: "memory")
#define LDS_WAIT() asm volatile("s_waitcnt lgkmcnt(0)" ::: "memory")

#define XB_TMO      128
#define XB_XCNT(j)  (256  + 64 * (j))
#define XB_XSUB(j)  (1280 + 64 * (j))
#define XB_XGEN(j)  (2304 + 64 * (j))
#define XB_TOP      3328
#define XB_TOPGEN   3392
#define XCD_BAR_WORDS 3456
#define XB_SPIN_CAP (1u << 18)
__device__ __forceinline__ unsigned xb_ld(unsigned* p)              { return __hip_atomic_load(p, __ATOMIC_RELAXED, __HIP_MEMORY_SCOPE_AGENT); }
__device__ __forceinline__ unsigned xb_add(unsigned* p, unsigned v) { return __hip_atomic_fetch_add(p, v, __ATOMIC_RELAXED, __HIP_MEMORY_SCOPE_AGENT); }
__device__ __forceinline__ unsigned xb_xcc_id() { return (unsigned)__builtin_amdgcn_s_getreg((3 << 11) | 20) & 0xFu; }
#define XB_SPIN(cond, bar) do { unsigned _sp = 0; while (cond) { __builtin_amdgcn_s_sleep(1); \
    if ((++_sp & 255u) == 0u) { if (xb_ld(&(bar)[XB_TMO])) break; if (_sp > XB_SPIN_CAP) { atomicAdd(&(bar)[XB_TMO], 1u); break; } } } } while (0)
struct XcdBarrier { unsigned* bar; unsigned x; volatile LAS unsigned* st; };
__device__ __forceinline__ XcdBarrier xcd_barrier_post(unsigned* bar, volatile LAS unsigned* st) {
    XcdBarrier b; b.bar = bar; b.x = xb_xcc_id(); b.st = st;
    if (threadIdx.x == 0) (void)xb_add(&bar[XB_XCNT(b.x)], 1u);
    return b;
}
__device__ __forceinline__ void xcd_barrier_complete(unsigned* bar, unsigned x, unsigned& nloc, unsigned& nx) {
    const unsigned G = gridDim.x * gridDim.y * gridDim.z;
    unsigned sum, cnt, mine, sp = 0u;
    for (;;) {
        sum = 0u; cnt = 0u; mine = 0u;
#pragma unroll
        for (unsigned j = 0; j < 16; ++j) { const unsigned c = xb_ld(&bar[XB_XCNT(j)]); sum += c; cnt += (c > 0u) ? 1u : 0u; mine = (j == x) ? c : mine; }
        if (sum == G) break;
        __builtin_amdgcn_s_sleep(1);
        if ((++sp & 255u) == 0u) { if (xb_ld(&bar[XB_TMO])) break; if (sp > XB_SPIN_CAP) { atomicAdd(&bar[XB_TMO], 1u); break; } }
    }
    nloc = mine > 0u ? mine : 1u; nx = cnt > 0u ? cnt : 1u;
}
__device__ __forceinline__ void xcd_barrier(const XcdBarrier& b) {
    asm volatile("s_waitcnt vmcnt(0)" ::: "memory");
    __syncthreads();
    if (threadIdx.x == 0) {
        unsigned* bar = b.bar;
        __builtin_amdgcn_s_waitcnt(0);
        unsigned nloc = b.st[0], nx = b.st[1];
        if (nloc == 0u) { xcd_barrier_complete(bar, b.x, nloc, nx); b.st[0] = nloc; b.st[1] = nx; }
        const unsigned old = xb_add(&bar[XB_XSUB(b.x)], 1u);
        const unsigned gen = old / nloc;
        if (old + 1u == (gen + 1u) * nloc) {
            __builtin_amdgcn_fence(__ATOMIC_RELEASE, "agent");
            asm volatile("s_waitcnt vmcnt(0)" ::: "memory");
            const unsigned og = xb_add(&bar[XB_TOP], 1u);
            const unsigned tg = og / nx;
            if (og + 1u == (tg + 1u) * nx) xb_add(&bar[XB_TOPGEN], 1u);
            else XB_SPIN(xb_ld(&bar[XB_TOPGEN]) == tg, bar);
            __builtin_amdgcn_fence(__ATOMIC_ACQUIRE, "agent");
            xb_add(&bar[XB_XGEN(b.x)], 1u);
            asm volatile("s_waitcnt vmcnt(0)" ::: "memory");
        } else {
            XB_SPIN(xb_ld(&bar[XB_XGEN(b.x)]) == gen, bar);
            __builtin_amdgcn_fence(__ATOMIC_ACQUIRE, "agent");
            asm volatile("s_waitcnt vmcnt(0)" ::: "memory");
        }
    }
    __syncthreads();
}

struct Args { const float* in[28]; float* out; unsigned char* ws; int ph_lo, ph_hi; };

__device__ __forceinline__ float wave_sum(float v) {
#pragma unroll
    for (int o = 1; o < 64; o <<= 1) v += __shfl_xor(v, o);
    return v;
}
__device__ __forceinline__ int t5_bucket(int rel) {
    const int nb = 16, max_exact = 8;
    const int sign_off = rel > 0 ? nb : 0;
    const int n = rel < 0 ? -rel : rel;
    const float nf = (float)(n > 1 ? n : 1);
    int large = max_exact + (int)(logf(nf / 8.0f) / 4.852030263919617f * 8.0f);
    large = large < nb - 1 ? large : nb - 1;
    return sign_off + (n < max_exact ? n : large);
}

__device__ __forceinline__ void wt_item(const float* W, int ldw, int srccol0, int srck0, const float* gain, bf16_t* WT, int ldk, int dstrow0, int dstk0, LAS float* scr, int lane) {
    const int c = lane & 7;
    if (W == nullptr) {
#pragma unroll
        for (int j = 0; j < 4; ++j) { const int n = (lane >> 3) + 8 * j; *(GAS u32x4*)(WT + (size_t)(dstrow0 + n) * ldk + dstk0 + 8 * c) = (u32x4){0u, 0u, 0u, 0u}; }
        return;
    }
    float wv[32];
#pragma unroll
    for (int i = 0; i < 32; ++i) { const int kk = 2 * i + (lane >> 5); wv[i] = W[(size_t)(srck0 + kk) * ldw + srccol0 + (lane & 31)]; }
    if (gain) {
#pragma unroll
        for (int i = 0; i < 32; ++i) wv[i] *= gain[srck0 + 2 * i + (lane >> 5)];
    }
#pragma unroll
    for (int i = 0; i < 32; ++i) scr[(2 * i + (lane >> 5)) * 33 + (lane & 31)] = wv[i];
    LDS_WAIT(); asm volatile("" ::: "memory");
#pragma unroll
    for (int j = 0; j < 4; ++j) { const int n = (lane >> 3) + 8 * j; const LAS float* s = scr + (8 * c) * 33 + n;
        u32x4 o; o.x = cvtpk(s[0 * 33], s[1 * 33]); o.y = cvtpk(s[2 * 33], s[3 * 33]); o.z = cvtpk(s[4 * 33], s[5 * 33]); o.w = cvtpk(s[6 * 33], s[7 * 33]);
        *(GAS u32x4*)(WT + (size_t)(dstrow0 + n) * ldk + dstk0 + 8 * c) = o; }
    LDS_WAIT(); asm volatile("" ::: "memory");
}

__device__ __forceinline__ int win_src_col(int b32) {
    const int pn = b32 >> 3, q = b32 & 7, bj = q >> 2, wc = q & 3;
    if (pn == 0) return OFF_Q_LAT + 32 * q;
    if (pn == 1) return bj == 0 ? OFF_KV_LAT + 32 * wc : (wc == 0 ? OFF_K_ROPE : -1);
    if (pn < 4) return OFF_DIFF_Q + 64 * (4 * (pn - 2) + wc) + 32 * bj;
    if (pn < 6) return OFF_DIFF_K + 64 * (4 * (pn - 4) + wc) + 32 * bj;
    return OFF_DIFF_V + 256 * (pn - 6) + 32 * q;
}


typedef const __attribute__((address_space(4))) Args* KArgs;
#define PHASE_PTRS() \
    KArgs ap = (KArgs)__builtin_amdgcn_kernarg_segment_ptr(); asm volatile("" : "+s"(ap)); \
    unsigned char* const ws = ap->ws; float* const out = ap->out; (void)out; \
    const float* const x = ap->in[0]; const float* const p_in = ap->in[1]; const float* const attn_norm_g = ap->in[2]; const float* const w_in = ap->in[3]; \
    const float* const q_lat_norm_g = ap->in[4]; const float* const w_uq = ap->in[5]; const float* const kv_lat_norm_g = ap->in[6]; const float* const w_ukv = ap->in[7]; \
    const float* const mla_q_norm_g = ap->in[8]; const float* const mla_k_norm_g = ap->in[9]; const float* const diff_q_norm_g = ap->in[10]; const float* const diff_k_norm_g = ap->in[11]; \
    const float* const lq1 = ap->in[12]; const float* const lk1 = ap->in[13]; const float* const lq2 = ap->in[14]; const float* const lk2 = ap->in[15]; \
    const float* const diff_out_norm_g = ap->in[16]; const float* const rel_bias = ap->in[17]; const float* const w_out = ap->in[18]; const float* const ffn_norm_g = ap->in[19]; \
    const float* const w_gate = ap->in[20]; const float* const w_up = ap->in[21]; const float* const conv_w = ap->in[22]; const float* const conv_b = ap->in[23]; const float* const w_down = ap->in[24]; \
    const float* const ple_norm_g = ap->in[25]; const float* const w_ple_gate = ap->in[26]; const float* const w_ple_proj = ap->in[27]; \
    bf16_t* const WIN = (bf16_t*)(ws + WS_WIN); bf16_t* const WUP = (bf16_t*)(ws + WS_WUP); bf16_t* const WUKV = (bf16_t*)(ws + WS_WUP + 512 * 1024); bf16_t* const WOUT = (bf16_t*)(ws + WS_WOUT); bf16_t* const WG = (bf16_t*)(ws + WS_WG); \
    bf16_t* const WU = (bf16_t*)(ws + WS_WU); bf16_t* const WD = (bf16_t*)(ws + WS_WD); bf16_t* const WPG = (bf16_t*)(ws + WS_WPG); bf16_t* const WPP = (bf16_t*)(ws + WS_WPP); \
    float* const ROPE = (float*)(ws + WS_ROPE); float* const BTAB = (float*)(ws + WS_BTAB); \
    float* const SSQ = (float*)(ws + WS_SSQ); float* const SSKV = (float*)(ws + WS_SSKV); float* const KRSS = (float*)(ws + WS_KRSS); float* const KRR = (float*)(ws + WS_KRR); \
    float* const SS1 = (float*)(ws + WS_SS1); float* const SS2 = (float*)(ws + WS_SS2); \
    bf16_t* const PB = (bf16_t*)(ws + WS_PB); bf16_t* const XN = (bf16_t*)(ws + WS_XN); bf16_t* const Z = (bf16_t*)(ws + WS_Z); bf16_t* const QR = (bf16_t*)(ws + WS_QR); \
    bf16_t* const KM = (bf16_t*)(ws + WS_KM); bf16_t* const VM = (bf16_t*)(ws + WS_VM); bf16_t* const DKI = (bf16_t*)(ws + WS_DKI); bf16_t* const DVI = (bf16_t*)(ws + WS_DVI); bf16_t* const Y = (bf16_t*)(ws + WS_Y); bf16_t* const OD = (bf16_t*)(ws + WS_OD); \
    bf16_t* const X1B = (bf16_t*)out; bf16_t* const GT = (bf16_t*)(ws + WS_G); bf16_t* const ACT = (bf16_t*)(ws + WS_ACT); bf16_t* const X2B = (bf16_t*)(ws + WS_X2B); bf16_t* const PRB = (bf16_t*)(ws + WS_PR); \
    (void)x; (void)p_in; (void)attn_norm_g; (void)w_in; (void)q_lat_norm_g; (void)w_uq; (void)kv_lat_norm_g; (void)w_ukv; (void)mla_q_norm_g; (void)mla_k_norm_g; (void)diff_q_norm_g; (void)diff_k_norm_g; \
    (void)lq1; (void)lk1; (void)lq2; (void)lk2; (void)diff_out_norm_g; (void)rel_bias; (void)w_out; (void)ffn_norm_g; (void)w_gate; (void)w_up; (void)conv_w; (void)conv_b; (void)w_down; (void)ple_norm_g; (void)w_ple_gate; (void)w_ple_proj; \
    (void)WIN; (void)WUP; (void)WUKV; (void)WOUT; (void)WG; (void)WU; (void)WD; (void)WPG; (void)WPP; (void)ROPE; (void)BTAB; (void)SSQ; (void)SSKV; (void)KRSS; (void)KRR; (void)SS1; (void)SS2; (void)PB; (void)XN; (void)Z; (void)QR; (void)KM; (void)VM; (void)DKI; (void)DVI; (void)Y; (void)OD; (void)X1B; (void)GT; (void)ACT; (void)X2B; (void)PRB

__global__ void __launch_bounds__(NWAVES * 64, 2) mk_fwd(Args args) {
    extern __shared__ __attribute__((aligned(16))) unsigned char lds_raw[];
    LAS unsigned char* lds = (LAS unsigned char*)lds_raw;
    volatile LAS unsigned* MISC = (volatile LAS unsigned*)(lds + MISC_OFF);
    const int tid = threadIdx.x, lane = tid & 63, wave = __builtin_amdgcn_readfirstlane(tid >> 6);
    const int G = gridDim.x, bx = blockIdx.x;
    const int vcu = (G % 8 == 0) ? (bx % 8) * (G / 8) + bx / 8 : bx;
    gu32* ctl = (gu32*)(args.ws + WS_CTL);
    if (tid < 64) MISC[tid] = 0u;
    __syncthreads();
    XcdBarrier bar = xcd_barrier_post((unsigned*)ctl + CW_BAR, MISC + 8);
    const int lo = args.ph_lo, hi_ph = args.ph_hi;
#ifndef PH_MASK
#define PH_MASK 0x3ff
#endif
#define IN(k) (((PH_MASK >> (k)) & 1) && lo <= (k) && (k) < hi_ph)
#define BOTH(k) (IN(k) && IN((k) + 1))
#ifndef REP_MASK
#define REP_MASK 0
#endif
#define NREP(k) (1 + ((REP_MASK >> (k)) & 1))
#define GRID_BAR() xcd_barrier(bar)
    const int gw = vcu * NWAVES + wave, NGW = G * NWAVES;

    if (IN(0)) {
        PHASE_PTRS();
        LAS float* scr = (LAS float*)(lds + wave * 16384);
        constexpr int I_IN = 64 * 16, I_UQ = 24 * 4, I_UKV = 32 * 2, I_OUT = 32 * 16, I_G = 88 * 16, I_U = 88 * 16, I_D = 32 * 44, I_PG = 32 * 16, I_PP = 32 * 4;
        constexpr int NITEMS = I_IN + I_UQ + I_UKV + I_OUT + I_G + I_U + I_PP;
        (void)I_D; (void)I_PG;
        for (int it = gw; it < NITEMS; it += NGW) {
            int r = it;
            if (r < I_IN) { const int nb = r / 16, kb = r % 16; const int sc = win_src_col(nb);
                wt_item(sc < 0 ? nullptr : w_in, IN_COLS, sc, 64 * kb, attn_norm_g, WIN, 1024, 32 * nb, 64 * kb, scr, lane); continue; } r -= I_IN;
            if (r < I_UQ) { wt_item(w_uq, 768, 32 * (r / 4), 64 * (r % 4), q_lat_norm_g, WUP, 256, 32 * (r / 4), 64 * (r % 4), scr, lane); continue; } r -= I_UQ;
            if (r < I_UKV) { const int nb = r / 2, kb = r % 2; const int pn = nb >> 3, q = nb & 7, bj = q >> 2, wc = q & 3;
                int sc; if (pn < 2) sc = 128 * (4 * pn + wc) + 32 * bj; else { const int p0 = 256 * (pn - 2) + 32 * q; sc = 128 * (p0 / 64) + 64 + (p0 % 64); }
                wt_item(w_ukv, 1024, sc, 64 * kb, kv_lat_norm_g, WUKV, 128, 32 * nb, 64 * kb, scr, lane); continue; } r -= I_UKV;
            if (r < I_OUT) { wt_item(w_out, 1024, 32 * (r / 16), 64 * (r % 16), nullptr, WOUT, 1024, 32 * (r / 16), 64 * (r % 16), scr, lane); continue; } r -= I_OUT;
            if (r < I_G) { wt_item(w_gate, D_FF, 32 * (r / 16), 64 * (r % 16), ffn_norm_g, WG, 1024, 32 * (r / 16), 64 * (r % 16), scr, lane); continue; } r -= I_G;
            if (r < I_U) { wt_item(w_up, D_FF, 32 * (r / 16), 64 * (r % 16), ffn_norm_g, WU, 1024, 32 * (r / 16), 64 * (r % 16), scr, lane); continue; } r -= I_U;
            wt_item(w_ple_proj, 1024, 32 * (r / 4), 64 * (r % 4), nullptr, WPP, 256, 32 * (r / 4), 64 * (r % 4), scr, lane);
        }
        for (int m0 = gw * 4; m0 < T_TOK; m0 += NGW * 4) {
            f32x4 v[4][4]; float s[4];
#pragma unroll
            for (int q = 0; q < 4; ++q) { const GAS f32x4* xr = (const GAS f32x4*)(x + (size_t)(m0 + q) * D_MODEL) + lane;
#pragma unroll
                for (int j = 0; j < 4; ++j) v[q][j] = xr[64 * j]; }
#pragma unroll
            for (int q = 0; q < 4; ++q) { s[q] = 0.f;
#pragma unroll
                for (int j = 0; j < 4; ++j) s[q] += sq4(v[q][j]); }
#pragma unroll
            for (int q = 0; q < 4; ++q) { const float r = rsqrtf(wave_sum(s[q]) * (1.0f / D_MODEL) + EPS);
                GAS u32x2* o8 = (GAS u32x2*)(XN + (size_t)(m0 + q) * D_MODEL) + lane;
#pragma unroll
                for (int j = 0; j < 4; ++j) o8[64 * j] = (u32x2){cvtpk(v[q][j][0] * r, v[q][j][1] * r), cvtpk(v[q][j][2] * r, v[q][j][3] * r)}; }
        }
        { const size_t n8 = ((T_TOK / 256) * (D_FF / 256) % G == 0) ? (size_t)T_TOK * PLE_DIM / 8 : 0;
          const size_t gt = (size_t)vcu * (NWAVES * 64) + tid, NGT = (size_t)G * NWAVES * 64;
          for (size_t i = gt; i < n8; i += 4 * NGT) { f32x4 a[4], b[4];
#pragma unroll
              for (int q = 0; q < 4; ++q) { const size_t ii = i + q * NGT; if (ii < n8) { a[q] = *(const GAS f32x4*)(p_in + ii * 8); b[q] = *(const GAS f32x4*)(p_in + ii * 8 + 4); } }
#pragma unroll
              for (int q = 0; q < 4; ++q) { const size_t ii = i + q * NGT; if (ii < n8) *(GAS u32x4*)(PB + ii * 8) = pack8(a[q], b[q]); } }
          for (size_t i = gt; i < (size_t)SEQ * 16; i += NGT) { const int pos = (int)(i >> 4), k = (int)(i & 15); const float inv = powf(10000.0f, -(float)k / 16.0f); const float ang = (float)pos * inv;
              ROPE[(size_t)pos * 32 + k] = cosf(ang); ROPE[(size_t)pos * 32 + 16 + k] = sinf(ang); }
          for (size_t i = gt; i < 4096; i += NGT) { const int h = (int)(i >> 10), k = (int)(i & 1023); BTAB[i] = (rel_bias[t5_bucket(63 - k) * 4 + h] - rel_bias[15 * 4 + h]) * LOG2E; }
          if (gw == 0) {
              const float s1 = wave_sum(lq1[lane] * lk1[lane]), s2 = wave_sum(lq2[lane] * lk2[lane]);
              float mq = fmaxf(fabsf(mla_q_norm_g[lane]), lane < 32 ? fabsf(mla_q_norm_g[64 + lane]) : 0.f), mk = fmaxf(fabsf(mla_k_norm_g[lane]), lane < 32 ? fabsf(mla_k_norm_g[64 + lane]) : 0.f);
              float dq = fabsf(diff_q_norm_g[lane]), dk = fabsf(diff_k_norm_g[lane]), mb = fmaxf(fabsf(rel_bias[lane]), fabsf(rel_bias[64 + lane]));
#pragma unroll
              for (int o = 1; o < 64; o <<= 1) { mq = fmaxf(mq, __shfl_xor(mq, o)); mk = fmaxf(mk, __shfl_xor(mk, o)); dq = fmaxf(dq, __shfl_xor(dq, o)); dk = fmaxf(dk, __shfl_xor(dk, o)); mb = fmaxf(mb, __shfl_xor(mb, o)); }
              if (lane == 0) { BTAB[4096] = expf(s1) - expf(s2) + 0.2f;
                  BTAB[4097] = 96.0f * mq * mk * 0.10206207261596577f * LOG2E;
                  BTAB[4098] = 64.0f * dq * dk * 0.125f * LOG2E + 2.0f * mb * LOG2E; } }
        }
        if (BOTH(0)) GRID_BAR();
    }
    if (IN(1)) for (int rep_ = 0; rep_ < NREP(1); ++rep_) {
        PHASE_PTRS();
        pg8::Gemm g{XN, WIN, T_TOK, 2048, 1024, 1024}; pg8::StaticOrder S; S.init(T_TOK, 2048, G, bx);
        EpiIn E{Z, DKI, DVI, SSQ, SSKV, KRR, KRSS, ROPE, diff_q_norm_g, diff_k_norm_g, mla_k_norm_g};
        pg8::gemm_phase(lds, g, S, E);
        if (BOTH(1)) GRID_BAR();
    }
    if (IN(2)) for (int rep_ = 0; rep_ < NREP(2); ++rep_) {
        PHASE_PTRS();
        int kq = 256, kkv = 128; asm volatile("" : "+s"(kq), "+s"(kkv));
        const int hq = G / 2;
        if (bx < hq) { pg8::Gemm g{Z, WUP, T_TOK, 768, kq, ZLD}; IdleOrder S{0, bx, hq, (T_TOK / 256) * 3, 3};
          EpiUp<false> E{QR, KM, VM, SSQ, SSKV, KRR, KRSS, mla_k_norm_g}; pg8::gemm_phase(lds, g, S, E); }
        else { pg8::Gemm g{Z + 256, WUKV, T_TOK, 1024, kkv, ZLD}; IdleOrder S{0, bx - hq, G - hq, (T_TOK / 256) * 4, 4};
          EpiUp<true> E{QR, KM, VM, SSQ, SSKV, KRR, KRSS, mla_k_norm_g}; pg8::gemm_phase(lds, g, S, E); }
        if (BOTH(2)) GRID_BAR();
    }
    if (IN(3)) {
        PHASE_PTRS();
        const bool att_fixed_mla = BTAB[4097] >= 0.f && BTAB[4097] < 64.0f, att_fixed_diff = BTAB[4098] >= 0.f && BTAB[4098] < 64.0f;
        if (vcu < 256) { const int vu = vcu;
        const int s = vu & 7, bh = vu >> 3;
        for (int i_ = 0; i_ < 4 * NREP(3); ++i_) { const int i = i_ & 3; const int qb = (i == 0) ? s : (i == 1) ? 15 - s : (i == 2) ? 16 + s : 31 - s;
            const int b = bh >> 3, h = bh & 7;
            attn::UnitP P{QR + 96 * h, 768, KM + kimg(12, b * 8 + h, 0, 0, 0), 0, VM + vimg(2, b * 8 + h, 0, 0, 0, 0, 0), 0, Y + 64 * h, 1024, qb, (long)b * SEQ, nullptr, BTAB + 4097, nullptr, nullptr, nullptr, nullptr};
#ifndef NO_MLA
            if (IW_MLA && att_fixed_mla) attn::attn_unit_iw<6, 2, true>(P, lds, ROPE, mla_q_norm_g); else attn::attn_unit<6, 2, true>(P, lds, ROPE, mla_q_norm_g);
#endif
            }
        for (int i_ = 0; i_ < 4 * NREP(4); ++i_) { const int i = i_ & 3; const int half = bh & 1, h = (bh >> 1) & 3, b = bh >> 3, m = i & 1;
            const int qb = (half == 0) ? ((i < 2) ? s : 31 - s) : ((i < 2) ? 8 + s : 23 - s); const int hm = 2 * h + m;
            attn::UnitP P{Z + Z_DQ + 64 * hm, ZLD, DKI + kimg(8, b * 8 + hm, 0, 0, 0), 0, DVI + vimg(4, b * 4 + h, 0, 0, 0, 0, 0), 0, OD + 128 * hm, 1024, qb, (long)b * SEQ, BTAB + 1024 * h, BTAB + 4098,
                          m ? OD + 128 * (2 * h) : nullptr, Y + 512 + 128 * h, diff_out_norm_g, BTAB + 4096};
#ifndef NO_DIFF
            if (IW_DIFF && att_fixed_diff) attn::attn_unit_iw2<4, 4, false>(P, lds, nullptr, nullptr); else attn::attn_unit<4, 4, false>(P, lds, nullptr, nullptr);
#endif
            }
        }
        if (BOTH(3)) GRID_BAR();
    }
    if (IN(5)) for (int rep_ = 0; rep_ < NREP(5); ++rep_) {
        PHASE_PTRS();
        pg8::Gemm g{Y, WOUT, T_TOK, 1024, 1024, 1024}; pg8::StaticOrder S; S.init(T_TOK, 1024, G, bx);
        EpiRes<false> E{x, X1B, SS1};
        pg8::gemm_phase(lds, g, S, E);
        if (BOTH(5)) GRID_BAR();
    }
    if (IN(6)) for (int rep_ = 0; rep_ < NREP(6); ++rep_) {
        PHASE_PTRS();
        pg8::Gemm g{X1B, WG, T_TOK, D_FF, 1024, 1024}; pg8::StaticOrder S; S.init(T_TOK, D_FF, G, bx);
        EpiGate E{GT, SS1};
        pg8::gemm_phase(lds, g, S, E);
        { const int nbusy = (T_TOK / 256) * (D_FF / 256) % G;
          if (nbusy > 0 && bx >= nbusy) { const int ic = bx - nbusy, per = (256 + (G - nbusy) - 1) / (G - nbusy);
              const int u0 = per * ic, u1 = (u0 + per < 256 ? u0 + per : 256);
              if (u0 < 256) { const int r0 = (u0 >> 2) * 256, r1 = ((u1 - 1) >> 2) * 256 + 256; convert_p_rows(p_in, PB, r0, r1 - r0, tid); }
              pg8::Gemm g2{PB, WPP, T_TOK, 1024, 256, 256}; PanelOrder S2{0, ic, per, 256}; EpiBf E2{PRB}; pg8::gemm_phase(lds, g2, S2, E2); } }
        if (BOTH(6)) GRID_BAR();
    }
    if (IN(7)) for (int rep_ = 0; rep_ < NREP(7); ++rep_) {
        PHASE_PTRS();
        pg8::Gemm g{X1B, WU, T_TOK, D_FF, 1024, 1024}; pg8::StaticOrder S; S.init(T_TOK, D_FF, G, bx);
        EpiUpAct E{GT, ACT, SS1, conv_w, conv_b};
        pg8::gemm_phase(lds, g, S, E);
        { const int nbusy = (T_TOK / 256) * (D_FF / 256) % G;
          if (nbusy > 0 && bx >= nbusy) { const int ic = bx - nbusy, per = (256 + (G - nbusy) - 1) / (G - nbusy);
              const int u0 = per * ic, u1 = (u0 + per < 256 ? u0 + per : 256);
              if (u0 < 256) { const int r0 = ((256 + u0) >> 2) * 256, r1 = ((256 + u1 - 1) >> 2) * 256 + 256; convert_p_rows(p_in, PB, r0, r1 - r0, tid); }
              pg8::Gemm g2{PB, WPP, T_TOK, 1024, 256, 256}; PanelOrder S2{256, ic, per, 256}; EpiBf E2{PRB}; pg8::gemm_phase(lds, g2, S2, E2); }
          else if (nbusy == 0) { pg8::Gemm g2{PB, WPP, T_TOK, 1024, 256, 256}; pg8::StaticOrder S2; S2.init(T_TOK, 1024, G, bx); EpiBf E2{PRB}; pg8::gemm_phase(lds, g2, S2, E2); }
          {
            constexpr int J_D = 32 * 44, J_PG = 32 * 16; LAS float* scr = (LAS float*)(lds + wave * 16384);
            const int w0 = nbusy > 0 ? (bx - nbusy) * NWAVES + wave : bx * NWAVES + wave, nw = (nbusy > 0 ? (G - nbusy) : G) * NWAVES;
            if (nbusy == 0 || bx >= nbusy)
                for (int it = w0; it < J_D + J_PG; it += nw) {
                    if (it < J_D) wt_item(w_down, 1024, 32 * (it / 44), 64 * (it % 44), nullptr, WD, D_FF, 32 * (it / 44), 64 * (it % 44), scr, lane);
                    else { const int r = it - J_D; wt_item(w_ple_gate, 1024, 32 * (r / 16), 64 * (r % 16), ple_norm_g, WPG, 1024, 32 * (r / 16), 64 * (r % 16), scr, lane); } } }
        }
        if (BOTH(7)) GRID_BAR();
    }
    if (IN(8)) {
        PHASE_PTRS();
        pg8::Gemm g{ACT, WD, T_TOK, 1024, D_FF, D_FF}; pg8::StaticOrder S; S.init(T_TOK, 1024, G, bx);
        EpiRes<true> E{X1B, X2B, SS2};
        pg8::gemm_phase(lds, g, S, E);
        if (BOTH(8)) GRID_BAR();
    }
    if (IN(9)) {
        PHASE_PTRS();
        { pg8::Gemm g{X2B, WPG, T_TOK, 1024, 1024, 1024}; pg8::StaticOrder S; S.init(T_TOK, 1024, G, bx); EpiPle E{out, X2B, PRB, SS2}; pg8::gemm_phase(lds, g, S, E); }
    }
#undef IN
#undef BOTH
#undef GRID_BAR
}

extern "C" void kernel_launch(void* const* d_in, const int* in_sizes, int n_in, void* d_out, int out_size, void* d_ws, size_t ws_size, hipStream_t stream) {
    static int grid = 0;
    if (grid == 0) {
        if (n_in != 28 || out_size != T_TOK * D_MODEL || ws_size < WS_END) { fprintf(stderr, "kernel_launch: unexpected shapes (n_in %d out %d ws %zu)\n", n_in, out_size, ws_size); grid = -1; return; }
        int dev = 0, cus = 0, per_cu = 0;
        if (hipGetDevice(&dev) != hipSuccess || hipDeviceGetAttribute(&cus, hipDeviceAttributeMultiprocessorCount, dev) != hipSuccess) { grid = -1; return; }
        if (hipFuncSetAttribute((const void*)mk_fwd, hipFuncAttributeMaxDynamicSharedMemorySize, LDS_BYTES) != hipSuccess) { fprintf(stderr, "kernel_launch: hipFuncSetAttribute failed\n"); grid = -1; return; }
        if (hipOccupancyMaxActiveBlocksPerMultiprocessor(&per_cu, (const void*)mk_fwd, NWAVES * 64, LDS_BYTES) != hipSuccess || per_cu < 1) { fprintf(stderr, "kernel_launch: occupancy query says %d blocks per CU\n", per_cu); }
        (void)hipGetLastError();
        grid = cus;
    }
    if (grid < 0) return;
    (void)hipMemsetAsync((char*)d_ws + WS_CTL, 0, CTL_ZERO_BYTES, stream);
    Args a{};
    for (int i = 0; i < 28; ++i) a.in[i] = (const float*)d_in[i];
    a.out = (float*)d_out; a.ws = (unsigned char*)d_ws;
#if MK_N_LAUNCHES == 1
    a.ph_lo = 0; a.ph_hi = N_PHASES;
    void* kargs[] = {&a};
    hipError_t e = hipLaunchCooperativeKernel((const void*)mk_fwd, dim3(grid), dim3(NWAVES * 64), kargs, LDS_BYTES, stream);
    if (e != hipSuccess) fprintf(stderr, "kernel_launch: cooperative launch failed: %s (grid %d)\n", hipGetErrorString(e), grid);
#else
    for (int ph = 0; ph < N_PHASES; ++ph) { a.ph_lo = ph; a.ph_hi = ph + 1; hipLaunchKernelGGL(mk_fwd, dim3(grid), dim3(NWAVES * 64), LDS_BYTES, stream, a); }
#endif
}
```

Baseline: 1.800 ms.

## Replace grid barriers with counters and dynamic attention queue, overlap weight prep

Replaces several grid-wide barriers with atomic completion counters. Attention units are now pulled from a dynamic work queue, and weight-transposition tiles for the later GEMMs are interleaved into the attention phase. The gate and up GEMMs are merged into one phase that uses per-tile flag waits instead of a barrier, and the PLE projection is moved after attention. It also makes small changes: the SiLU sign is folded differently, some loads become nontemporal, and the phase-2 split ratio changes. The aim is to remove barrier idle time and load imbalance, at the cost of complex spin-wait synchronisation that has bounded timeouts and could cause correctness hazards.

```diff
diff --git a/kernel.hip b/kernel.hip
--- a/kernel.hip
+++ b/kernel.hip
@@ -52,7 +52,8 @@
 
 template <class Epi, class Sched>
 __device__ __forceinline__ void gemm_phase(LAS unsigned char* lds, const Gemm g, const Sched& S, const Epi& E) {
-    const int tid = threadIdx.x, wid = __builtin_amdgcn_readfirstlane(tid >> 6), lane = tid & 63, wr = wid >> 2, wc = wid & 3, fr = lane & 15, fq = lane >> 4;
+    int tid = threadIdx.x; asm volatile("" : "+v"(tid));
+    const int wid = __builtin_amdgcn_readfirstlane(tid >> 6), lane = tid & 63, wr = wid >> 2, wc = wid & 3, fr = lane & 15, fq = lane >> 4;
     const int K = g.K, nt = K / BK, lda = g.lda;
     unsigned voffA[2], voffB[2];
 #pragma unroll
@@ -288,7 +289,7 @@
                 for (int bj = 0; bj < 2; ++bj) *(u32x4*)(Gt + (size_t)row * D_FF + col0 + bj * 128) = pack8(acc[ai][bj][m][0] * r, acc[ai][bj][m][1] * r); }
     }
 };
-template <int CTRL> __device__ __forceinline__ unsigned dpp_ror(unsigned v) { return (unsigned)__builtin_amdgcn_mov_dpp((int)v, CTRL, 0xf, 0xf, false); }
+template <int CTRL> __device__ __forceinline__ unsigned dpp_ror(unsigned v) { return (unsigned)__builtin_amdgcn_update_dpp(0, (int)v, CTRL, 0xf, 0xf, false); }
 struct EpiUpAct {
     const bf16_t* Gt; bf16_t* ACT; const float* SS; const float* cw; const float* cb;
     __device__ __forceinline__ void operator()(const AccT& acc, const pg8::Unit& u, int wr, int wc, int fr, int fq) const {
@@ -298,7 +299,7 @@
 #pragma unroll
             for (int h = 0; h < 2; ++h) { const f32x4 a = *(const f32x4*)(cw + col + 4 * h), b = *(const f32x4*)(cw + D_FF + col + 4 * h), c = *(const f32x4*)(cw + 2 * D_FF + col + 4 * h), d = *(const f32x4*)(cb + col + 4 * h);
 #pragma unroll
-                for (int e = 0; e < 4; ++e) { w0[4 * h + e] = -LOG2E * a[e]; w1[4 * h + e] = -LOG2E * b[e]; w2[4 * h + e] = -LOG2E * c[e]; bb[4 * h + e] = -LOG2E * d[e]; } }
+                for (int e = 0; e < 4; ++e) { w0[4 * h + e] = a[e]; w1[4 * h + e] = b[e]; w2[4 * h + e] = c[e]; bb[4 * h + e] = d[e]; } }
 #pragma unroll
             for (int ai = 0; ai < 2; ++ai) { const int strip0 = u.pm * 256 + ai * 128 + wr * 64;
                 const bool seq0 = (strip0 & (SEQ - 1)) == 0;
@@ -308,7 +309,7 @@
 #pragma unroll
                 for (int m = 0; m < 4; ++m) g[m + 1] = *(const u32x4*)(Gt + (size_t)(strip0 + 16 * m + fr) * D_FF + col);
 #pragma unroll
-                for (int m = 0; m < 4; ++m) { const int row = strip0 + 16 * m + fr; const float r = rstd_from16(SS, row, fq) * (-0.6931471805599453f);
+                for (int m = 0; m < 4; ++m) { const int row = strip0 + 16 * m + fr; const float r = rstd_from16(SS, row, fq);
                     float uu[8]; { const f32x4 a = acc[ai][bj][m][0] * r, b = acc[ai][bj][m][1] * r;
 #pragma unroll
                         for (int e = 0; e < 4; ++e) { uu[e] = a[e]; uu[4 + e] = b[e]; } }
@@ -319,8 +320,8 @@
                         const unsigned x0 = (unsigned)__builtin_amdgcn_update_dpp((int)dpp_ror<0x122>(g[m][w]), (int)g[m + 1][w], 0x112, 0xf, 0xf, false);
 #pragma unroll
                         for (int hh = 0; hh < 2; ++hh) { const int e = 2 * w + hh; const float a0 = hh ? bfhi(x0) : bflo(x0), a1 = hh ? bfhi(x1) : bflo(x1), a2 = hh ? bfhi(x2) : bflo(x2);
-                            const float t = bb[e] + w0[e] * a0 + w1[e] * a1 + w2[e] * a2;
-                            o[e] = t * __builtin_amdgcn_rcpf(1.0f + __builtin_amdgcn_exp2f(t)) * uu[e]; } }
+                            const float c = bb[e] + w0[e] * a0 + w1[e] * a1 + w2[e] * a2;
+                            o[e] = c * __builtin_amdgcn_rcpf(1.0f + __builtin_amdgcn_exp2f(-c * LOG2E)) * uu[e]; } }
                     u32x4 wv; wv.x = cvtpk(o[0], o[1]); wv.y = cvtpk(o[2], o[3]); wv.z = cvtpk(o[4], o[5]); wv.w = cvtpk(o[6], o[7]);
                     *(u32x4*)(ACT + (size_t)row * D_FF + col) = wv; } } }
     }
@@ -374,7 +375,7 @@
     const size_t e0 = (size_t)row0 * PLE_DIM / 8, n8 = (size_t)nrows * PLE_DIM / 8;
     for (size_t i = tid; i < n8; i += 4 * NWAVES_C * 64) { f32x4 a[4], b[4];
 #pragma unroll
-        for (int q = 0; q < 4; ++q) { const size_t ii = i + (size_t)q * NWAVES_C * 64; if (ii < n8) { a[q] = *(const GAS f32x4*)(p_in + (e0 + ii) * 8); b[q] = *(const GAS f32x4*)(p_in + (e0 + ii) * 8 + 4); } }
+        for (int q = 0; q < 4; ++q) { const size_t ii = i + (size_t)q * NWAVES_C * 64; if (ii < n8) { a[q] = __builtin_nontemporal_load((const GAS f32x4*)(p_in + (e0 + ii) * 8)); b[q] = __builtin_nontemporal_load((const GAS f32x4*)(p_in + (e0 + ii) * 8 + 4)); } }
 #pragma unroll
         for (int q = 0; q < 4; ++q) { const size_t ii = i + (size_t)q * NWAVES_C * 64; if (ii < n8) *(GAS u32x4*)(PB + (e0 + ii) * 8) = pack8(a[q], b[q]); } }
     asm volatile("s_waitcnt vmcnt(0)" ::: "memory"); __syncthreads();
@@ -395,7 +396,7 @@
     static constexpr int LDS_K = 0, LDS_V = NKSL * KSLOT, LDS_WS = LDS_V + 3 * VSLOT, LDS_OST = LDS_WS + 2048, OSTW = ND * 2048, LDS_BIAS = LDS_OST + 8 * OSTW, LDS_END = LDS_BIAS + 4096;
     static constexpr int NKD = (NCH > 8) ? 2 : 1, NVD = (ND * 4) / 8, NDMA = NKD + NVD;
 };
-struct UnitP { const bf16_t* Q; int ldq; const bf16_t* K; int ldk; const bf16_t* V; int ldv; bf16_t* O; int ldo; int qb; long rowbase; const float* btab; const float* bound; const bf16_t* O1; bf16_t* Yc; const float* gout; const float* lamp; };
+struct UnitP { const bf16_t* Q; int ldq; const bf16_t* K; int ldk; const bf16_t* V; int ldv; bf16_t* O; int ldo; int qb; long rowbase; const float* btab; const float* bound; const bf16_t* O1; bf16_t* Yc; const float* gout; const float* lamp; unsigned* qhead; unsigned qbase; volatile LAS unsigned* qw; };
 
 constexpr float THR = 8.0f;
 
@@ -558,6 +559,7 @@
         { const int k_ = ks0; ks0 = ks1; ks1 = ks2; ks2 = k_; const int v_ = vsm; vsm = vs0; vs0 = vs1; vs1 = v_; }
     }
     if (grp == 0) AT_BAR();
+    unsigned nx_ = 0u; if (P.qhead != nullptr && wid == 0 && lane == 0) nx_ = __hip_atomic_fetch_add(P.qhead, 1u, __ATOMIC_RELAXED, __HIP_MEMORY_SCOPE_AGENT) + P.qbase;
     { auto rr = __builtin_amdgcn_permlane32_swap(__float_as_uint(l_reg), __float_as_uint(l_reg), false, false); l_reg = __uint_as_float(rr[0]) + __uint_as_float(rr[1]); }
     if (hi == 0) wsf[32 + r32] = l_reg;
     asm volatile("s_waitcnt lgkmcnt(0)" ::: "memory");
@@ -588,6 +590,7 @@
               const float r = rsqrtf(ss * (1.0f / 128.0f) + EPS);
               *(u32x4*)(Yp + (size_t)(i * RPI) * 1024) = pack8(a * g0 * r, b * g1 * r); }
       } }
+    if (P.qhead != nullptr && wid == 0 && lane == 0) *P.qw = nx_;
     AT_BAR();
 #undef DMA_K
 #undef DMA_V
@@ -729,6 +732,7 @@
 #undef DRAIN
 #undef ROTATE
 #undef SLOT
+    unsigned nx_ = 0u; if (P.qhead != nullptr && wid == 0 && lane == 0) nx_ = __hip_atomic_fetch_add(P.qhead, 1u, __ATOMIC_RELAXED, __HIP_MEMORY_SCOPE_AGENT) + P.qbase;
     { auto rr = __builtin_amdgcn_permlane32_swap(__float_as_uint(l_reg), __float_as_uint(l_reg), false, false); l_reg = __uint_as_float(rr[0]) + __uint_as_float(rr[1]); }
     if (hi == 0) wsf[32 + r32] = l_reg;
     asm volatile("s_waitcnt lgkmcnt(0)" ::: "memory");
@@ -759,6 +763,7 @@
               const float r = rsqrtf(ss * (1.0f / 128.0f) + EPS);
               *(u32x4*)(Yp + (size_t)(i * RPI) * 1024) = pack8(a * g0 * r, b * g1 * r); }
       } }
+    if (P.qhead != nullptr && wid == 0 && lane == 0) *P.qw = nx_;
     AT_BAR();
 #undef DMA_K
 #undef DMA_V
@@ -900,6 +905,7 @@
 #undef DRAIN
 #undef ROTATE
 #undef PW_ADVANCE
+    unsigned nx_ = 0u; if (P.qhead != nullptr && wid == 0 && lane == 0) nx_ = __hip_atomic_fetch_add(P.qhead, 1u, __ATOMIC_RELAXED, __HIP_MEMORY_SCOPE_AGENT) + P.qbase;
     { auto rr = __builtin_amdgcn_permlane32_swap(__float_as_uint(l_reg), __float_as_uint(l_reg), false, false); l_reg = __uint_as_float(rr[0]) + __uint_as_float(rr[1]); }
     if (hi == 0) wsf[32 + r32] = l_reg;
     asm volatile("s_waitcnt lgkmcnt(0)" ::: "memory");
@@ -930,6 +936,7 @@
               const float r = rsqrtf(ss * (1.0f / 128.0f) + EPS);
               *(u32x4*)(Yp + (size_t)(i * RPI) * 1024) = pack8(a * g0 * r, b * g1 * r); }
       } }
+    if (P.qhead != nullptr && wid == 0 && lane == 0) *P.qw = nx_;
     AT_BAR();
 #undef DMA_K
 #undef DMA_V
@@ -954,7 +961,7 @@
 constexpr size_t WS_WUP = 5 * MiB;
 constexpr size_t WS_WOUT = 7 * MiB;
 constexpr size_t WS_WG = 9 * MiB;
-constexpr size_t WS_WU = 15 * MiB;
+constexpr size_t WS_WU = WS_WG + (size_t)2816 * 1024 * 2;
 constexpr size_t WS_WD = 21 * MiB;
 constexpr size_t WS_WPG = 27 * MiB;
 constexpr size_t WS_WPP = 29 * MiB;
@@ -982,6 +989,10 @@
 constexpr size_t WS_X2B = 128 * MiB;
 constexpr size_t WS_PR = 64 * MiB;
 constexpr size_t WS_END = 512 * MiB;
+constexpr int CW_P2DONE = 8256;
+constexpr int CW_GDONE = 8320;
+constexpr int CW_P3DONE = 8384;
+constexpr int CW_Q = 8192;
 constexpr int CW_BAR = 1024;
 constexpr int RING_BYTES = 131072, LDS_BYTES = 155648, MISC_OFF = LDS_BYTES - 256;
 static_assert(attn::Cfg<4, 4, 4>::LDS_END <= MISC_OFF && attn::Cfg<6, 2, 4>::LDS_END <= MISC_OFF && MISC_OFF + 256 <= 160 * 1024, "attention LDS map");
@@ -1077,7 +1088,7 @@
     }
     float wv[32];
 #pragma unroll
-    for (int i = 0; i < 32; ++i) { const int kk = 2 * i + (lane >> 5); wv[i] = W[(size_t)(srck0 + kk) * ldw + srccol0 + (lane & 31)]; }
+    for (int i = 0; i < 32; ++i) { const int kk = 2 * i + (lane >> 5); wv[i] = __builtin_nontemporal_load(W + (size_t)(srck0 + kk) * ldw + srccol0 + (lane & 31)); }
     if (gain) {
 #pragma unroll
         for (int i = 0; i < 32; ++i) wv[i] *= gain[srck0 + 2 * i + (lane >> 5)];
@@ -1125,6 +1136,28 @@
     (void)lq1; (void)lk1; (void)lq2; (void)lk2; (void)diff_out_norm_g; (void)rel_bias; (void)w_out; (void)ffn_norm_g; (void)w_gate; (void)w_up; (void)conv_w; (void)conv_b; (void)w_down; (void)ple_norm_g; (void)w_ple_gate; (void)w_ple_proj; \
     (void)WIN; (void)WUP; (void)WUKV; (void)WOUT; (void)WG; (void)WU; (void)WD; (void)WPG; (void)WPP; (void)ROPE; (void)BTAB; (void)SSQ; (void)SSKV; (void)KRSS; (void)KRR; (void)SS1; (void)SS2; (void)PB; (void)XN; (void)Z; (void)QR; (void)KM; (void)VM; (void)DKI; (void)DVI; (void)Y; (void)OD; (void)X1B; (void)GT; (void)ACT; (void)X2B; (void)PRB
 
+__device__ __forceinline__ void ffn_wait(unsigned* cnt, int G) {
+    if (threadIdx.x == 0) { unsigned sp_ = 0u; while (__hip_atomic_load(cnt, __ATOMIC_RELAXED, __HIP_MEMORY_SCOPE_AGENT) < (unsigned)G && ++sp_ < (1u << 22)) __builtin_amdgcn_s_sleep(2);
+                            __builtin_amdgcn_fence(__ATOMIC_ACQUIRE, "agent"); }
+    __syncthreads();
+}
+struct EpiUpActW {
+    EpiUpAct eu; unsigned* cnt; int G, u0_pm, u0_pn, u1_pm, u1_pn;
+    __device__ __forceinline__ void operator()(const AccT& acc, const pg8::Unit& u, int wr, int wc, int fr, int fq) const {
+        if (u.pm == u0_pm && u.pn == u0_pn) ffn_wait(cnt, G);
+        else if (u.pm == u1_pm && u.pn == u1_pn) ffn_wait(cnt + 16, G);
+        eu(acc, u, wr, wc, fr, fq);
+    }
+};
+struct EpiGateW {
+    EpiGate eg; unsigned* cnt; int p5_pm, p5_pn;
+    __device__ __forceinline__ void operator()(const AccT& acc, const pg8::Unit& u, int wr, int wc, int fr, int fq) const {
+        eg(acc, u, wr, wc, fr, fq);
+        if (u.pm == p5_pm && u.pn == p5_pn) {
+            asm volatile("s_waitcnt vmcnt(0)" ::: "memory"); __syncthreads();
+            if (threadIdx.x == 0) { __builtin_amdgcn_fence(__ATOMIC_RELEASE, "agent"); (void)__hip_atomic_fetch_add(cnt, 1u, __ATOMIC_RELAXED, __HIP_MEMORY_SCOPE_AGENT); } }
+    }
+};
 __global__ void __launch_bounds__(NWAVES * 64, 2) mk_fwd(Args args) {
     extern __shared__ __attribute__((aligned(16))) unsigned char lds_raw[];
     LAS unsigned char* lds = (LAS unsigned char*)lds_raw;
@@ -1153,8 +1186,8 @@
         PHASE_PTRS();
         LAS float* scr = (LAS float*)(lds + wave * 16384);
         constexpr int I_IN = 64 * 16, I_UQ = 24 * 4, I_UKV = 32 * 2, I_OUT = 32 * 16, I_G = 88 * 16, I_U = 88 * 16, I_D = 32 * 44, I_PG = 32 * 16, I_PP = 32 * 4;
-        constexpr int NITEMS = I_IN + I_UQ + I_UKV + I_OUT + I_G + I_U + I_PP;
-        (void)I_D; (void)I_PG;
+        constexpr int NITEMS = I_IN + I_UQ + I_UKV + I_PP;
+        (void)I_D; (void)I_PG; (void)I_OUT; (void)I_G; (void)I_U; (void)I_PP;
         for (int it = gw; it < NITEMS; it += NGW) {
             int r = it;
             if (r < I_IN) { const int nb = r / 16, kb = r % 16; const int sc = win_src_col(nb);
@@ -1163,9 +1196,6 @@
             if (r < I_UKV) { const int nb = r / 2, kb = r % 2; const int pn = nb >> 3, q = nb & 7, bj = q >> 2, wc = q & 3;
                 int sc; if (pn < 2) sc = 128 * (4 * pn + wc) + 32 * bj; else { const int p0 = 256 * (pn - 2) + 32 * q; sc = 128 * (p0 / 64) + 64 + (p0 % 64); }
                 wt_item(w_ukv, 1024, sc, 64 * kb, kv_lat_norm_g, WUKV, 128, 32 * nb, 64 * kb, scr, lane); continue; } r -= I_UKV;
-            if (r < I_OUT) { wt_item(w_out, 1024, 32 * (r / 16), 64 * (r % 16), nullptr, WOUT, 1024, 32 * (r / 16), 64 * (r % 16), scr, lane); continue; } r -= I_OUT;
-            if (r < I_G) { wt_item(w_gate, D_FF, 32 * (r / 16), 64 * (r % 16), ffn_norm_g, WG, 1024, 32 * (r / 16), 64 * (r % 16), scr, lane); continue; } r -= I_G;
-            if (r < I_U) { wt_item(w_up, D_FF, 32 * (r / 16), 64 * (r % 16), ffn_norm_g, WU, 1024, 32 * (r / 16), 64 * (r % 16), scr, lane); continue; } r -= I_U;
             wt_item(w_ple_proj, 1024, 32 * (r / 4), 64 * (r % 4), nullptr, WPP, 256, 32 * (r / 4), 64 * (r % 4), scr, lane);
         }
         for (int m0 = gw * 4; m0 < T_TOK; m0 += NGW * 4) {
@@ -1173,7 +1203,7 @@
 #pragma unroll
             for (int q = 0; q < 4; ++q) { const GAS f32x4* xr = (const GAS f32x4*)(x + (size_t)(m0 + q) * D_MODEL) + lane;
 #pragma unroll
-                for (int j = 0; j < 4; ++j) v[q][j] = xr[64 * j]; }
+                for (int j = 0; j < 4; ++j) v[q][j] = __builtin_nontemporal_load(xr + 64 * j); }
 #pragma unroll
             for (int q = 0; q < 4; ++q) { s[q] = 0.f;
 #pragma unroll
@@ -1216,35 +1246,60 @@
     if (IN(2)) for (int rep_ = 0; rep_ < NREP(2); ++rep_) {
         PHASE_PTRS();
         int kq = 256, kkv = 128; asm volatile("" : "+s"(kq), "+s"(kkv));
-        const int hq = G / 2;
+        const int hq = (G * 5) / 16;
         if (bx < hq) { pg8::Gemm g{Z, WUP, T_TOK, 768, kq, ZLD}; IdleOrder S{0, bx, hq, (T_TOK / 256) * 3, 3};
           EpiUp<false> E{QR, KM, VM, SSQ, SSKV, KRR, KRSS, mla_k_norm_g}; pg8::gemm_phase(lds, g, S, E); }
         else { pg8::Gemm g{Z + 256, WUKV, T_TOK, 1024, kkv, ZLD}; IdleOrder S{0, bx - hq, G - hq, (T_TOK / 256) * 4, 4};
           EpiUp<true> E{QR, KM, VM, SSQ, SSKV, KRR, KRSS, mla_k_norm_g}; pg8::gemm_phase(lds, g, S, E); }
-        if (BOTH(2)) GRID_BAR();
+        asm volatile("s_waitcnt vmcnt(0)" ::: "memory"); __syncthreads();
+        if (tid == 0) { __builtin_amdgcn_fence(__ATOMIC_RELEASE, "agent"); (void)__hip_atomic_fetch_add((unsigned*)ctl + CW_P2DONE, 1u, __ATOMIC_RELAXED, __HIP_MEMORY_SCOPE_AGENT); }
     }
     if (IN(3)) {
         PHASE_PTRS();
         const bool att_fixed_mla = BTAB[4097] >= 0.f && BTAB[4097] < 64.0f, att_fixed_diff = BTAB[4098] >= 0.f && BTAB[4098] < 64.0f;
-        if (vcu < 256) { const int vu = vcu;
-        const int s = vu & 7, bh = vu >> 3;
-        for (int i_ = 0; i_ < 4 * NREP(3); ++i_) { const int i = i_ & 3; const int qb = (i == 0) ? s : (i == 1) ? 15 - s : (i == 2) ? 16 + s : 31 - s;
-            const int b = bh >> 3, h = bh & 7;
-            attn::UnitP P{QR + 96 * h, 768, KM + kimg(12, b * 8 + h, 0, 0, 0), 0, VM + vimg(2, b * 8 + h, 0, 0, 0, 0, 0), 0, Y + 64 * h, 1024, qb, (long)b * SEQ, nullptr, BTAB + 4097, nullptr, nullptr, nullptr, nullptr};
-#ifndef NO_MLA
-            if (IW_MLA && att_fixed_mla) attn::attn_unit_iw<6, 2, true>(P, lds, ROPE, mla_q_norm_g); else attn::attn_unit<6, 2, true>(P, lds, ROPE, mla_q_norm_g);
-#endif
-            }
-        for (int i_ = 0; i_ < 4 * NREP(4); ++i_) { const int i = i_ & 3; const int half = bh & 1, h = (bh >> 1) & 3, b = bh >> 3, m = i & 1;
-            const int qb = (half == 0) ? ((i < 2) ? s : 31 - s) : ((i < 2) ? 8 + s : 23 - s); const int hm = 2 * h + m;
-            attn::UnitP P{Z + Z_DQ + 64 * hm, ZLD, DKI + kimg(8, b * 8 + hm, 0, 0, 0), 0, DVI + vimg(4, b * 4 + h, 0, 0, 0, 0, 0), 0, OD + 128 * hm, 1024, qb, (long)b * SEQ, BTAB + 1024 * h, BTAB + 4098,
-                          m ? OD + 128 * (2 * h) : nullptr, Y + 512 + 128 * h, diff_out_norm_g, BTAB + 4096};
-#ifndef NO_DIFF
-            if (IW_DIFF && att_fixed_diff) attn::attn_unit_iw2<4, 4, false>(P, lds, nullptr, nullptr); else attn::attn_unit<4, 4, false>(P, lds, nullptr, nullptr);
-#endif
-            }
-        }
-        if (BOTH(3)) GRID_BAR();
+        { volatile LAS unsigned* QW = MISC + 16; unsigned* qhead = (unsigned*)ctl + CW_Q;
+          constexpr int N_DIFF = 512, N_ATT = 512 + 1024, CV_TILES = 32 * 16 + 88 * 16 + 88 * 16 + 32 * 44 + 32 * 16, CV_PER = 32, N_ITEMS = N_ATT + CV_TILES / CV_PER;
+          static_assert(CV_TILES % CV_PER == 0, "whole chunks");
+          int item = bx; bool p2ok = false;
+          while (item < N_ITEMS) {
+            if (item < N_DIFF) { const int qb = 31 - (item >> 4), b = (item & 15) >> 2, h = item & 3;
+#pragma unroll 1
+              for (int m = 0; m < 2; ++m) { const int hm = 2 * h + m;
+                attn::UnitP P{Z + Z_DQ + 64 * hm, ZLD, DKI + kimg(8, b * 8 + hm, 0, 0, 0), 0, DVI + vimg(4, b * 4 + h, 0, 0, 0, 0, 0), 0, OD + 128 * hm, 1024, qb, (long)b * SEQ, BTAB + 1024 * h, BTAB + 4098,
+                              m ? OD + 128 * (2 * h) : nullptr, Y + 512 + 128 * h, diff_out_norm_g, BTAB + 4096, m ? qhead : nullptr, (unsigned)G, QW};
+                if (IW_DIFF && att_fixed_diff) attn::attn_unit_iw2<4, 4, false>(P, lds, nullptr, nullptr); else attn::attn_unit<4, 4, false>(P, lds, nullptr, nullptr); }
+            } else if (item >= N_ATT) {
+              PHASE_PTRS();
+              LAS float* scr = (LAS float*)(lds + wave * 16384);
+#pragma unroll 1
+              for (int jt = 0; jt < CV_PER / NWAVES; ++jt) { int r = (item - N_ATT) * CV_PER + jt * NWAVES + wave;
+                if (r < 32 * 16) { wt_item(w_out, 1024, 32 * (r / 16), 64 * (r % 16), nullptr, WOUT, 1024, 32 * (r / 16), 64 * (r % 16), scr, lane); continue; } r -= 32 * 16;
+                if (r < 88 * 16) { wt_item(w_gate, D_FF, 32 * (r / 16), 64 * (r % 16), ffn_norm_g, WG, 1024, 32 * (r / 16), 64 * (r % 16), scr, lane); continue; } r -= 88 * 16;
+                if (r < 88 * 16) { wt_item(w_up, D_FF, 32 * (r / 16), 64 * (r % 16), ffn_norm_g, WU, 1024, 32 * (r / 16), 64 * (r % 16), scr, lane); continue; } r -= 88 * 16;
+                if (r < 32 * 44) { wt_item(w_down, 1024, 32 * (r / 44), 64 * (r % 44), nullptr, WD, D_FF, 32 * (r / 44), 64 * (r % 44), scr, lane); continue; } r -= 32 * 44;
+                wt_item(w_ple_gate, 1024, 32 * (r / 16), 64 * (r % 16), ple_norm_g, WPG, 1024, 32 * (r / 16), 64 * (r % 16), scr, lane); }
+              __syncthreads();
+              if (tid == 0) QW[0] = __hip_atomic_fetch_add(qhead, 1u, __ATOMIC_RELAXED, __HIP_MEMORY_SCOPE_AGENT) + (unsigned)G;
+              __syncthreads();
+            } else { const int j = item - N_DIFF, qb = 31 - (j >> 5), bh = j & 31, b = bh >> 3, h = bh & 7;
+              if (!p2ok) {
+                if (tid == 0) { unsigned sp_ = 0u; while (__hip_atomic_load((unsigned*)ctl + CW_P2DONE, __ATOMIC_RELAXED, __HIP_MEMORY_SCOPE_AGENT) < (unsigned)G && ++sp_ < (1u << 22)) __builtin_amdgcn_s_sleep(2);
+                                __builtin_amdgcn_fence(__ATOMIC_ACQUIRE, "agent"); }
+                __syncthreads(); p2ok = true; }
+              attn::UnitP P{QR + 96 * h, 768, KM + kimg(12, b * 8 + h, 0, 0, 0), 0, VM + vimg(2, b * 8 + h, 0, 0, 0, 0, 0), 0, Y + 64 * h, 1024, qb, (long)b * SEQ, nullptr, BTAB + 4097, nullptr, nullptr, nullptr, nullptr,
+                            qhead, (unsigned)G, QW};
+              if (IW_MLA && att_fixed_mla) attn::attn_unit_iw<6, 2, true>(P, lds, ROPE, mla_q_norm_g); else attn::attn_unit<6, 2, true>(P, lds, ROPE, mla_q_norm_g); }
+            item = __builtin_amdgcn_readfirstlane((int)QW[0]);
+          } }
+        asm volatile("s_waitcnt vmcnt(0)" ::: "memory"); __syncthreads();
+        if (tid == 0) { __builtin_amdgcn_fence(__ATOMIC_RELEASE, "agent"); (void)__hip_atomic_fetch_add((unsigned*)ctl + CW_P3DONE, 1u, __ATOMIC_RELAXED, __HIP_MEMORY_SCOPE_AGENT); }
+        { PHASE_PTRS();
+          const int per = (512 + G - 1) / G, u0 = per * bx, u1 = (u0 + per < 512 ? u0 + per : 512);
+          if (u0 < 512) { const int r0 = (u0 >> 2) * 256, r1 = ((u1 - 1) >> 2) * 256 + 256; convert_p_rows(p_in, PB, r0, r1 - r0, tid);
+              pg8::Gemm g2{PB, WPP, T_TOK, 1024, 256, 256}; PanelOrder S2{0, bx, per, 512}; EpiBf E2{PRB}; pg8::gemm_phase(lds, g2, S2, E2); } }
+        if (tid == 0) { unsigned sp_ = 0u; while (__hip_atomic_load((unsigned*)ctl + CW_P3DONE, __ATOMIC_RELAXED, __HIP_MEMORY_SCOPE_AGENT) < (unsigned)G && ++sp_ < (1u << 22)) __builtin_amdgcn_s_sleep(2);
+                        __builtin_amdgcn_fence(__ATOMIC_ACQUIRE, "agent"); }
+        __syncthreads();
     }
     if (IN(5)) for (int rep_ = 0; rep_ < NREP(5); ++rep_) {
         PHASE_PTRS();
@@ -1253,38 +1308,22 @@
         pg8::gemm_phase(lds, g, S, E);
         if (BOTH(5)) GRID_BAR();
     }
-    if (IN(6)) for (int rep_ = 0; rep_ < NREP(6); ++rep_) {
-        PHASE_PTRS();
-        pg8::Gemm g{X1B, WG, T_TOK, D_FF, 1024, 1024}; pg8::StaticOrder S; S.init(T_TOK, D_FF, G, bx);
-        EpiGate E{GT, SS1};
-        pg8::gemm_phase(lds, g, S, E);
-        { const int nbusy = (T_TOK / 256) * (D_FF / 256) % G;
-          if (nbusy > 0 && bx >= nbusy) { const int ic = bx - nbusy, per = (256 + (G - nbusy) - 1) / (G - nbusy);
-              const int u0 = per * ic, u1 = (u0 + per < 256 ? u0 + per : 256);
-              if (u0 < 256) { const int r0 = (u0 >> 2) * 256, r1 = ((u1 - 1) >> 2) * 256 + 256; convert_p_rows(p_in, PB, r0, r1 - r0, tid); }
-              pg8::Gemm g2{PB, WPP, T_TOK, 1024, 256, 256}; PanelOrder S2{0, ic, per, 256}; EpiBf E2{PRB}; pg8::gemm_phase(lds, g2, S2, E2); } }
-        if (BOTH(6)) GRID_BAR();
-    }
-    if (IN(7)) for (int rep_ = 0; rep_ < NREP(7); ++rep_) {
-        PHASE_PTRS();
-        pg8::Gemm g{X1B, WU, T_TOK, D_FF, 1024, 1024}; pg8::StaticOrder S; S.init(T_TOK, D_FF, G, bx);
-        EpiUpAct E{GT, ACT, SS1, conv_w, conv_b};
-        pg8::gemm_phase(lds, g, S, E);
-        { const int nbusy = (T_TOK / 256) * (D_FF / 256) % G;
-          if (nbusy > 0 && bx >= nbusy) { const int ic = bx - nbusy, per = (256 + (G - nbusy) - 1) / (G - nbusy);
-              const int u0 = per * ic, u1 = (u0 + per < 256 ? u0 + per : 256);
-              if (u0 < 256) { const int r0 = ((256 + u0) >> 2) * 256, r1 = ((256 + u1 - 1) >> 2) * 256 + 256; convert_p_rows(p_in, PB, r0, r1 - r0, tid); }
-              pg8::Gemm g2{PB, WPP, T_TOK, 1024, 256, 256}; PanelOrder S2{256, ic, per, 256}; EpiBf E2{PRB}; pg8::gemm_phase(lds, g2, S2, E2); }
-          else if (nbusy == 0) { pg8::Gemm g2{PB, WPP, T_TOK, 1024, 256, 256}; pg8::StaticOrder S2; S2.init(T_TOK, 1024, G, bx); EpiBf E2{PRB}; pg8::gemm_phase(lds, g2, S2, E2); }
-          {
-            constexpr int J_D = 32 * 44, J_PG = 32 * 16; LAS float* scr = (LAS float*)(lds + wave * 16384);
-            const int w0 = nbusy > 0 ? (bx - nbusy) * NWAVES + wave : bx * NWAVES + wave, nw = (nbusy > 0 ? (G - nbusy) : G) * NWAVES;
-            if (nbusy == 0 || bx >= nbusy)
-                for (int it = w0; it < J_D + J_PG; it += nw) {
-                    if (it < J_D) wt_item(w_down, 1024, 32 * (it / 44), 64 * (it % 44), nullptr, WD, D_FF, 32 * (it / 44), 64 * (it % 44), scr, lane);
-                    else { const int r = it - J_D; wt_item(w_ple_gate, 1024, 32 * (r / 16), 64 * (r % 16), ple_norm_g, WPG, 1024, 32 * (r / 16), 64 * (r % 16), scr, lane); } } }
+    if (IN(6)) {
+        { PHASE_PTRS();
+          bool six;
+          { pg8::Gemm g{X1B, WG, T_TOK, D_FF, 1024, 1024}; pg8::StaticOrder S; S.init(T_TOK, D_FF, G, bx);
+            pg8::Unit u5, u6; u5.pm = -1; u5.pn = -1; (void)S.next(4, u5); six = S.next(5, u6);
+            EpiGateW E{EpiGate{GT, SS1}, (unsigned*)ctl + CW_GDONE, six ? u5.pm : -1, six ? u5.pn : -1};
+            pg8::gemm_phase(lds, g, S, E); }
+          if (tid == 0) { __builtin_amdgcn_fence(__ATOMIC_RELEASE, "agent");
+              if (!six) (void)__hip_atomic_fetch_add((unsigned*)ctl + CW_GDONE, 1u, __ATOMIC_RELAXED, __HIP_MEMORY_SCOPE_AGENT);
+              (void)__hip_atomic_fetch_add((unsigned*)ctl + CW_GDONE + 16, 1u, __ATOMIC_RELAXED, __HIP_MEMORY_SCOPE_AGENT); }
+          { pg8::Gemm g{X1B, WU, T_TOK, D_FF, 1024, 1024}; pg8::StaticOrder S; S.init(T_TOK, D_FF, G, (bx + G / 2) % G);
+            pg8::Unit ua, ub; ua.pm = -1; ua.pn = -1; ub.pm = -1; ub.pn = -1; (void)S.next(0, ua); (void)S.next(1, ub);
+            EpiUpActW E{EpiUpAct{GT, ACT, SS1, conv_w, conv_b}, (unsigned*)ctl + CW_GDONE, G, ua.pm, ua.pn, ub.pm, ub.pn};
+            pg8::gemm_phase(lds, g, S, E); }
         }
-        if (BOTH(7)) GRID_BAR();
+        if (BOTH(6) || IN(8)) GRID_BAR();
     }
     if (IN(8)) {
         PHASE_PTRS();
```

New measurement: 1.761 ms, median of 2. 2.1% less time.
